# Optimization experiments

Hardware: AMD Instinct MI355X
Metric: run time of the kernel (lower is better)

The kernel has to match this reference:

```python
"""Two consecutive layers of a hybrid diffusion / flow-matching backbone over latent tokens, with context tokens as an un-noised prefix of the same trunk.

Inputs:
  x      (BATCH, SEQ, D_MODEL)      noisy latent tokens of a flattened GRID_W-wide latent grid
  c      (BATCH, D_MODEL)           per-sample conditioning vector (timestep + pooled condition)
  ctx    (BATCH, CTX_LEN, D_MODEL)  context tokens (same layer weights, read only context)
  c_ctx  (D_MODEL,)                 learned constant conditioning vector for context tokens
  plus all layer parameters (see setup_inputs).
Output:
  (BATCH, SEQ, D_MODEL) latent stream after DEPTH layers.

Layer 2k  : parallel head groups [A dense GQA + qk-RMSNorm + 2-D axial rotary | B multi-head latent attention]
Layer 2k+1: parallel head groups [C windowed GQA (+-128) with sink logits + 2-D rotary | D 2-D neighbourhood attention]
Every layer: sandwich-normed adaLN-modulated token mixer, then sandwich-normed adaLN-modulated SwiGLU FFN.
"""
import jax
import jax.numpy as jnp
from jax import lax

D_MODEL = 2048
BATCH = 2
SEQ = 8192
DEPTH = 2

GRID_W = 64
CTX_LEN = 256
HEAD_DIM = 128
ROPE_BASE = 10000.0
EPS = 1e-6
Q_BLOCK = 128
NEG = -1e30

A_HEADS = 8
A_KV_HEADS = 2
B_HEADS = 8
B_Q_RANK = 512
B_KV_RANK = 512
B_NOPE = 128
B_ROPE = 64
B_V = 128
C_HEADS = 8
C_KV_HEADS = 2
C_WINDOW = 128
D_HEADS = 8
NA_KH = 8
NA_KW = 16

A_IN = (A_HEADS + 2 * A_KV_HEADS) * HEAD_DIM
B_IN = B_Q_RANK + B_KV_RANK + B_ROPE
AB_IN = A_IN + B_IN
AB_MIX = A_HEADS * HEAD_DIM + B_HEADS * B_V
C_IN = (C_HEADS + 2 * C_KV_HEADS) * HEAD_DIM
D_IN = 3 * D_HEADS * HEAD_DIM
CD_IN = C_IN + D_IN
CD_MIX = (C_HEADS + D_HEADS) * HEAD_DIM
D_FF = -(-8 * D_MODEL // (3 * 256)) * 256
N_AB = (DEPTH + 1) // 2
N_CD = DEPTH // 2


def rmsnorm(x, g):
    xf = x.astype(jnp.float32)
    xf = xf * lax.rsqrt(jnp.mean(xf * xf, axis=-1, keepdims=True) + EPS)
    return (xf * g.astype(jnp.float32)).astype(x.dtype)


def modulate(n, shift, scale):
    return n * (1 + scale) + shift


def swiglu(u, wg, wu, wd):
    return (jax.nn.silu(u @ wg) * (u @ wu)) @ wd


def rope_2d(n_tok, dim, dtype):
    t = jnp.arange(n_tok, dtype=jnp.int32)
    row = (t // GRID_W).astype(jnp.float32)
    col = (t % GRID_W).astype(jnp.float32)
    half = dim // 2
    inv_freq = ROPE_BASE ** (-jnp.arange(0, half, 2, dtype=jnp.float32) / half)
    ar = row[:, None] * inv_freq[None, :]
    ac = col[:, None] * inv_freq[None, :]
    ang = jnp.concatenate([ar, ar, ac, ac], axis=-1)
    return jnp.cos(ang).astype(dtype), jnp.sin(ang).astype(dtype)


def apply_rope(x, cos, sin):
    x1, x2, x3, x4 = jnp.split(x, 4, axis=-1)
    rot = jnp.concatenate([-x2, x1, -x4, x3], axis=-1)
    return x * cos[:, None, :] + rot * sin[:, None, :]


def softmax_attend(q, k, v, scale):
    s = jnp.einsum('bqgrd,bkgd->bgrqk', q, k, preferred_element_type=jnp.float32) * scale
    p = jax.nn.softmax(s, axis=-1).astype(v.dtype)
    return jnp.einsum('bgrqk,bkgd->bqgrd', p, v)


def dense_blocked(q, k, v, scale):
    B, L = q.shape[:2]
    nb = L // Q_BLOCK
    qb = jnp.moveaxis(q.reshape((B, nb, Q_BLOCK) + q.shape[2:]), 1, 0)
    ob = lax.map(lambda qi: softmax_attend(qi, k, v, scale), qb)
    return jnp.moveaxis(ob, 0, 1).reshape((B, L) + ob.shape[3:])


def qkv_heads(p, n_q, n_kv, qn, kn):
    B, L = p.shape[:2]
    q, k, v = jnp.split(p, [n_q * HEAD_DIM, (n_q + n_kv) * HEAD_DIM], axis=-1)
    q = rmsnorm(q.reshape(B, L, n_q, HEAD_DIM), qn)
    k = rmsnorm(k.reshape(B, L, n_kv, HEAD_DIM), kn)
    return q, k, v.reshape(B, L, n_kv, HEAD_DIM)


def mixer_a(p_lat, p_ctx, qn, kn, cos, sin, need_ctx):
    B, L = p_lat.shape[:2]
    n_ctx = p_ctx.shape[1]
    R = A_HEADS // A_KV_HEADS
    scale = HEAD_DIM ** -0.5
    qc, kc, vc = qkv_heads(p_ctx, A_HEADS, A_KV_HEADS, qn, kn)
    ql, kl, vl = qkv_heads(p_lat, A_HEADS, A_KV_HEADS, qn, kn)
    ql = apply_rope(ql, cos, sin)
    kl = apply_rope(kl, cos, sin)
    k_all = jnp.concatenate([kc, kl], axis=1)
    v_all = jnp.concatenate([vc, vl], axis=1)
    o_lat = dense_blocked(ql.reshape(B, L, A_KV_HEADS, R, HEAD_DIM), k_all, v_all, scale).reshape(B, L, A_HEADS * HEAD_DIM)
    o_ctx = None
    if need_ctx:
        o_ctx = softmax_attend(qc.reshape(B, n_ctx, A_KV_HEADS, R, HEAD_DIM), kc, vc, scale).reshape(B, n_ctx, A_HEADS * HEAD_DIM)
    return o_lat, o_ctx


def mla_heads(p, qa_n, kva_n, w_uq, w_ukv, rope):
    B, L = p.shape[:2]
    cq, ckv, kr = jnp.split(p, [B_Q_RANK, B_Q_RANK + B_KV_RANK], axis=-1)
    q = (rmsnorm(cq, qa_n) @ w_uq).reshape(B, L, B_HEADS, B_NOPE + B_ROPE)
    kv = (rmsnorm(ckv, kva_n) @ w_ukv).reshape(B, L, B_HEADS, B_NOPE + B_V)
    q_nope, q_rope = jnp.split(q, [B_NOPE], axis=-1)
    k_nope, v = jnp.split(kv, [B_NOPE], axis=-1)
    kr = kr[:, :, None, :]
    if rope is not None:
        q_rope = apply_rope(q_rope, rope[0], rope[1])
        kr = apply_rope(kr, rope[0], rope[1])
    q = jnp.concatenate([q_nope, q_rope], axis=-1)[:, :, :, None, :]
    k = jnp.concatenate([k_nope, jnp.broadcast_to(kr, (B, L, B_HEADS, B_ROPE))], axis=-1)
    return q, k, v


def mixer_b(p_lat, p_ctx, qa_n, kva_n, w_uq, w_ukv, cos, sin, need_ctx):
    B, L = p_lat.shape[:2]
    n_ctx = p_ctx.shape[1]
    scale = (B_NOPE + B_ROPE) ** -0.5
    qc, kc, vc = mla_heads(p_ctx, qa_n, kva_n, w_uq, w_ukv, None)
    ql, kl, vl = mla_heads(p_lat, qa_n, kva_n, w_uq, w_ukv, (cos, sin))
    k_all = jnp.concatenate([kc, kl], axis=1)
    v_all = jnp.concatenate([vc, vl], axis=1)
    o_lat = dense_blocked(ql, k_all, v_all, scale).reshape(B, L, B_HEADS * B_V)
    o_ctx = None
    if need_ctx:
        o_ctx = softmax_attend(qc, kc, vc, scale).reshape(B, n_ctx, B_HEADS * B_V)
    return o_lat, o_ctx


def mixer_c(p_lat, p_ctx, qn, kn, sink, cos, sin, need_ctx):
    B, L = p_lat.shape[:2]
    n_ctx = p_ctx.shape[1]
    G, R = C_KV_HEADS, C_HEADS // C_KV_HEADS
    nb = L // Q_BLOCK
    scale = HEAD_DIM ** -0.5
    sink_gr = sink.reshape(G, R).astype(jnp.float32)
    qc, kc, vc = qkv_heads(p_ctx, C_HEADS, C_KV_HEADS, qn, kn)
    ql, kl, vl = qkv_heads(p_lat, C_HEADS, C_KV_HEADS, qn, kn)
    ql = apply_rope(ql, cos, sin)
    kl = apply_rope(kl, cos, sin)
    qb = ql.reshape(B, nb, Q_BLOCK, G, R, HEAD_DIM)

    def band(t):
        tp = jnp.pad(t, ((0, 0), (Q_BLOCK, Q_BLOCK), (0, 0), (0, 0)))
        tb = tp.reshape(B, nb + 2, Q_BLOCK, G, HEAD_DIM)
        return jnp.concatenate([tb[:, :-2], tb[:, 1:-1], tb[:, 2:]], axis=2)

    kb, vb = band(kl), band(vl)
    n_idx = jnp.arange(nb)[:, None, None]
    qpos = n_idx * Q_BLOCK + jnp.arange(Q_BLOCK)[None, :, None]
    kpos = (n_idx - 1) * Q_BLOCK + jnp.arange(3 * Q_BLOCK)[None, None, :]
    valid = (jnp.abs(kpos - qpos) <= C_WINDOW) & (kpos >= 0) & (kpos < L)
    s_win = jnp.einsum('bnqgrd,bnkgd->bngrqk', qb, kb, preferred_element_type=jnp.float32) * scale
    s_win = jnp.where(valid[None, :, None, None], s_win, NEG)
    s_ctx = jnp.einsum('bnqgrd,bkgd->bngrqk', qb, kc, preferred_element_type=jnp.float32) * scale
    s_sink = jnp.broadcast_to(sink_gr[None, None, :, :, None, None], s_ctx.shape[:-1] + (1,))
    p = jax.nn.softmax(jnp.concatenate([s_ctx, s_win, s_sink], axis=-1), axis=-1).astype(vb.dtype)
    o = (jnp.einsum('bngrqk,bkgd->bnqgrd', p[..., :n_ctx], vc)
         + jnp.einsum('bngrqk,bnkgd->bnqgrd', p[..., n_ctx:n_ctx + 3 * Q_BLOCK], vb))
    o_lat = o.reshape(B, L, C_HEADS * HEAD_DIM)
    o_ctx = None
    if need_ctx:
        qcg = qc.reshape(B, n_ctx, G, R, HEAD_DIM)
        s = jnp.einsum('bqgrd,bkgd->bgrqk', qcg, kc, preferred_element_type=jnp.float32) * scale
        s_sink_c = jnp.broadcast_to(sink_gr[None, :, :, None, None], s.shape[:-1] + (1,))
        pc = jax.nn.softmax(jnp.concatenate([s, s_sink_c], axis=-1), axis=-1)[..., :n_ctx].astype(vc.dtype)
        o_ctx = jnp.einsum('bgrqk,bkgd->bqgrd', pc, vc).reshape(B, n_ctx, C_HEADS * HEAD_DIM)
    return o_lat, o_ctx


def mixer_d(p_lat, p_ctx, qn, kn, rpb, need_ctx):
    B, L = p_lat.shape[:2]
    n_ctx = p_ctx.shape[1]
    rows = L // GRID_W
    kh = min(NA_KH, rows)
    scale = HEAD_DIM ** -0.5
    qc, kc, vc = qkv_heads(p_ctx, D_HEADS, D_HEADS, qn, kn)
    ql, kl, vl = qkv_heads(p_lat, D_HEADS, D_HEADS, qn, kn)
    grid = (B, rows, GRID_W, D_HEADS, HEAD_DIM)
    qg, kg, vg = ql.reshape(grid), kl.reshape(grid), vl.reshape(grid)
    cols = jnp.arange(GRID_W)
    col_start = jnp.clip(cols - NA_KW // 2, 0, GRID_W - NA_KW)
    col_idx = col_start[:, None] + jnp.arange(NA_KW)[None, :]
    bias_cols = rpb[:, :, col_idx - cols[:, None] + NA_KW - 1].astype(jnp.float32)

    def row_block(args):
        qr, r = args
        rs = jnp.clip(r - kh // 2, 0, rows - kh)
        kq = lax.dynamic_slice_in_dim(kg, rs, kh, axis=1)[:, :, col_idx]
        vq = lax.dynamic_slice_in_dim(vg, rs, kh, axis=1)[:, :, col_idx]
        s_nb = jnp.einsum('bchd,bicjhd->bhcij', qr, kq, preferred_element_type=jnp.float32) * scale
        di = rs + jnp.arange(kh) - r
        s_nb = s_nb + jnp.transpose(bias_cols[:, di + NA_KH - 1], (0, 2, 1, 3))[None]
        s_ctx = jnp.einsum('bchd,bkhd->bhck', qr, kc, preferred_element_type=jnp.float32) * scale
        s = jnp.concatenate([s_ctx, s_nb.reshape(B, D_HEADS, GRID_W, kh * NA_KW)], axis=-1)
        p = jax.nn.softmax(s, axis=-1).astype(vq.dtype)
        p_nb = p[..., n_ctx:].reshape(B, D_HEADS, GRID_W, kh, NA_KW)
        return (jnp.einsum('bhck,bkhd->bchd', p[..., :n_ctx], vc)
                + jnp.einsum('bhcij,bicjhd->bchd', p_nb, vq))

    o = lax.map(row_block, (jnp.moveaxis(qg, 1, 0), jnp.arange(rows)))
    o_lat = jnp.moveaxis(o, 0, 1).reshape(B, L, D_HEADS * HEAD_DIM)
    o_ctx = None
    if need_ctx:
        o_ctx = softmax_attend(qc[:, :, :, None, :], kc, vc, scale).reshape(B, n_ctx, D_HEADS * HEAD_DIM)
    return o_lat, o_ctx


def setup_inputs(seed: int = 0) -> dict:
    key = jax.random.key(seed)
    ks = iter(jax.random.split(key, 32))
    f32 = jnp.float32

    def nrm(shape, s=1.0):
        return jax.random.normal(next(ks), shape, f32) * s

    def gain(shape):
        return 1.0 + nrm(shape, 0.02)

    D = D_MODEL
    return {
        'x': nrm((BATCH, SEQ, D)),
        'c': nrm((BATCH, D)),
        'ctx': nrm((BATCH, CTX_LEN, D)),
        'c_ctx': nrm((D,)),
        'w_mod': nrm((DEPTH, D, 6 * D), D ** -0.5),
        'b_mod': nrm((DEPTH, 6 * D), 0.02),
        'g_mix_pre': gain((DEPTH, D)),
        'g_mix_post': gain((DEPTH, D)),
        'g_ffn_pre': gain((DEPTH, D)),
        'g_ffn_post': gain((DEPTH, D)),
        'w_gate': nrm((DEPTH, D, D_FF), D ** -0.5),
        'w_up': nrm((DEPTH, D, D_FF), D ** -0.5),
        'w_down': nrm((DEPTH, D_FF, D), D_FF ** -0.5),
        'ab_w_in': nrm((N_AB, D, AB_IN), D ** -0.5),
        'ab_w_out': nrm((N_AB, AB_MIX, D), AB_MIX ** -0.5),
        'a_q_norm': gain((N_AB, HEAD_DIM)),
        'a_k_norm': gain((N_AB, HEAD_DIM)),
        'b_q_norm': gain((N_AB, B_Q_RANK)),
        'b_kv_norm': gain((N_AB, B_KV_RANK)),
        'b_w_uq': nrm((N_AB, B_Q_RANK, B_HEADS * (B_NOPE + B_ROPE)), B_Q_RANK ** -0.5),
        'b_w_ukv': nrm((N_AB, B_KV_RANK, B_HEADS * (B_NOPE + B_V)), B_KV_RANK ** -0.5),
        'cd_w_in': nrm((N_CD, D, CD_IN), D ** -0.5),
        'cd_w_out': nrm((N_CD, CD_MIX, D), CD_MIX ** -0.5),
        'c_q_norm': gain((N_CD, HEAD_DIM)),
        'c_k_norm': gain((N_CD, HEAD_DIM)),
        'c_sink': nrm((N_CD, C_HEADS), 0.5),
        'd_q_norm': gain((N_CD, HEAD_DIM)),
        'd_k_norm': gain((N_CD, HEAD_DIM)),
        'd_rpb': nrm((N_CD, D_HEADS, 2 * NA_KH - 1, 2 * NA_KW - 1), 0.1),
    }


def reference(x, c, ctx, c_ctx, w_mod, b_mod, g_mix_pre, g_mix_post, g_ffn_pre, g_ffn_post,
              w_gate, w_up, w_down, ab_w_in, ab_w_out, a_q_norm, a_k_norm, b_q_norm, b_kv_norm,
              b_w_uq, b_w_ukv, cd_w_in, cd_w_out, c_q_norm, c_k_norm, c_sink, d_q_norm, d_k_norm, d_rpb):
    L = x.shape[1]
    cos_h, sin_h = rope_2d(L, HEAD_DIM, x.dtype)
    cos_r, sin_r = rope_2d(L, B_ROPE, x.dtype)
    h_lat, h_ctx = x, ctx
    for i in range(DEPTH):
        last = i == DEPTH - 1
        need_ctx = not last
        mod_lat = (jax.nn.silu(c) @ w_mod[i] + b_mod[i])[:, None, :]
        mod_ctx = (jax.nn.silu(c_ctx) @ w_mod[i] + b_mod[i])[None, None, :]
        sh1_l, sc1_l, gt1_l, sh2_l, sc2_l, gt2_l = jnp.split(mod_lat, 6, axis=-1)
        sh1_c, sc1_c, gt1_c, sh2_c, sc2_c, gt2_c = jnp.split(mod_ctx, 6, axis=-1)

        u_lat = modulate(rmsnorm(h_lat, g_mix_pre[i]), sh1_l, sc1_l)
        u_ctx = modulate(rmsnorm(h_ctx, g_mix_pre[i]), sh1_c, sc1_c)
        if i % 2 == 0:
            j = i // 2
            p_lat = u_lat @ ab_w_in[j]
            p_ctx = u_ctx @ ab_w_in[j]
            oa_l, oa_c = mixer_a(p_lat[..., :A_IN], p_ctx[..., :A_IN], a_q_norm[j], a_k_norm[j], cos_h, sin_h, need_ctx)
            ob_l, ob_c = mixer_b(p_lat[..., A_IN:], p_ctx[..., A_IN:], b_q_norm[j], b_kv_norm[j],
                                 b_w_uq[j], b_w_ukv[j], cos_r, sin_r, need_ctx)
            o_lat = jnp.concatenate([oa_l, ob_l], axis=-1) @ ab_w_out[j]
            if need_ctx:
                o_ctx = jnp.concatenate([oa_c, ob_c], axis=-1) @ ab_w_out[j]
        else:
            j = i // 2
            p_lat = u_lat @ cd_w_in[j]
            p_ctx = u_ctx @ cd_w_in[j]
            oc_l, oc_c = mixer_c(p_lat[..., :C_IN], p_ctx[..., :C_IN], c_q_norm[j], c_k_norm[j], c_sink[j],
                                 cos_h, sin_h, need_ctx)
            od_l, od_c = mixer_d(p_lat[..., C_IN:], p_ctx[..., C_IN:], d_q_norm[j], d_k_norm[j], d_rpb[j], need_ctx)
            o_lat = jnp.concatenate([oc_l, od_l], axis=-1) @ cd_w_out[j]
            if need_ctx:
                o_ctx = jnp.concatenate([oc_c, od_c], axis=-1) @ cd_w_out[j]
        h_lat = h_lat + gt1_l * rmsnorm(o_lat, g_mix_post[i])
        if need_ctx:
            h_ctx = h_ctx + gt1_c * rmsnorm(o_ctx, g_mix_post[i])

        f_lat = swiglu(modulate(rmsnorm(h_lat, g_ffn_pre[i]), sh2_l, sc2_l), w_gate[i], w_up[i], w_down[i])
        h_lat = h_lat + gt2_l * rmsnorm(f_lat, g_ffn_post[i])
        if need_ctx:
            f_ctx = swiglu(modulate(rmsnorm(h_ctx, g_ffn_pre[i]), sh2_c, sc2_c), w_gate[i], w_up[i], w_down[i])
            h_ctx = h_ctx + gt2_c * rmsnorm(f_ctx, g_ffn_post[i])
    return h_lat
```

## Files before the change

### kernel.hip

```cpp
#include <hip/hip_runtime.h>
#include <hip/hip_cooperative_groups.h>
#include <cstdio>
#include <cstdint>
namespace cg = cooperative_groups;
__device__ __forceinline__ int fresh_tid() { int t = threadIdx.x; asm volatile("" : "+v"(t)); return t; }
namespace pg8 {
#define PG8_LAS __attribute__((address_space(3)))
typedef unsigned short bf16_t;
typedef short bf16x8 __attribute__((ext_vector_type(8)));
typedef float f32x4 __attribute__((ext_vector_type(4)));
typedef unsigned u32x4 __attribute__((ext_vector_type(4)));
constexpr int BM = 256, BK = 64, HALF = 128, HTB = HALF * BK * 2  , STAGE_BYTES = 8 * HTB, NXCD = 8, WGM = 8;

__host__ __device__ __forceinline__ int lds_byte(int r, int c) { const int st = (r >> 4) * 2 + (c >> 5), rr = r & 15, cc = c & 31, ob = rr * 64 + cc * 2; return st * 1024 + (ob ^ (((ob >> 9) & 1) << 5)); }
__host__ __device__ __forceinline__ void stage_rc(int b, int& R, int& C) { const int st = b / 1024, sb = b % 1024, swz = sb ^ (((sb >> 9) & 1) << 5); R = (st >> 1) * 16 + swz / 64; C = (st & 1) * 32 + (swz % 64) / 2; }
__host__ __device__ __forceinline__ int perm32(int rho) { const int n = rho >> 4, i = rho & 15; return 8 * (i >> 2) + 4 * n + (i & 3); }

struct Unit { int pm, pn; };
struct Gemm { const bf16_t* A; const bf16_t* Bt; int M, N, K, lda; };

struct StaticOrder {
    int nM, nN, nwg, G, c;
    __host__ __device__ void init(int M, int N, int G_, int c_) { nM = M / BM; nN = N / BM; nwg = nM * nN; G = G_; c = c_; }
    __host__ __device__ bool next(int i, Unit& u) const {
        const long L = (long)i * G + c; if (L >= nwg) return false;
        int wgid = (int)L; { const int q = nwg / NXCD, r = nwg % NXCD, xcd = wgid % NXCD, off = wgid / NXCD; wgid = (xcd < r ? xcd * (q + 1) : r * (q + 1) + (xcd - r) * q) + off; }
        const int nig = WGM * nN, gid = wgid / nig, fm = gid * WGM, gsz = (nM - fm) < WGM ? (nM - fm) : WGM;
        u.pm = fm + ((wgid % nig) % gsz); u.pn = (wgid % nig) / gsz; return true;
    }
    __device__ __forceinline__ void a_ready(const Unit&) const {}
    __device__ __forceinline__ void done(const Unit&) const {}
};


__device__ __forceinline__ unsigned cvt_pk_bf16(float lo, float hi) { unsigned r; asm volatile("v_cvt_pk_bf16_f32 %0, %1, %2" : "=v"(r) : "v"(lo), "v"(hi)); return r; }
struct EpiBf16 {
    static constexpr bool PERM = true, AFTER_DRAIN = false;
    bf16_t* O; int ldc;
    __device__ __forceinline__ void operator()(const f32x4 (&acc)[2][2][4][2], const Unit& u, int wr, int wc, int fr, int fq) const {
        const int row0 = u.pm * BM + wr * 64 + fr, col0 = u.pn * BM + wc * 32 + 8 * fq;
#pragma unroll
        for (int ai = 0; ai < 2; ++ai)
#pragma unroll
            for (int m = 0; m < 4; ++m) { bf16_t* rowp = O + (size_t)(row0 + ai * HALF + m * 16) * ldc + col0;
#pragma unroll
                for (int bj = 0; bj < 2; ++bj) { const f32x4 v0 = acc[ai][bj][m][0], v1 = acc[ai][bj][m][1];
                    u32x4 w; w.x = cvt_pk_bf16(v0[0], v0[1]); w.y = cvt_pk_bf16(v0[2], v0[3]); w.z = cvt_pk_bf16(v1[0], v1[1]); w.w = cvt_pk_bf16(v1[2], v1[3]);
                    *(u32x4*)(rowp + bj * HALF) = w; } }
    }
};
struct EpiF32 {
    static constexpr bool PERM = false, AFTER_DRAIN = false;
    float* O; int ldc;
    __device__ __forceinline__ void operator()(const f32x4 (&acc)[2][2][4][2], const Unit& u, int wr, int wc, int fr, int fq) const {
        const int row0 = u.pm * BM + wr * 64 + fr, col0 = u.pn * BM + wc * 32 + 4 * fq;
#pragma unroll
        for (int ai = 0; ai < 2; ++ai)
#pragma unroll
            for (int m = 0; m < 4; ++m) { float* rowp = O + (size_t)(row0 + ai * HALF + m * 16) * ldc + col0;
#pragma unroll
                for (int bj = 0; bj < 2; ++bj)
#pragma unroll
                    for (int n = 0; n < 2; ++n) *(f32x4*)(rowp + bj * HALF + n * 16) = acc[ai][bj][m][n]; }
    }
};
__device__ __forceinline__ float silu_mul(float g, float u) { return g * __builtin_amdgcn_rcpf(1.0f + __builtin_amdgcn_exp2f(-1.4426950408889634f * g)) * u; }
struct EpiSwiglu {
    static constexpr bool PERM = true, AFTER_DRAIN = false;
    bf16_t* O; int ldc;
    __device__ __forceinline__ void operator()(const f32x4 (&acc)[2][2][4][2], const Unit& u, int wr, int wc, int fr, int fq) const {
        const int row0 = u.pm * BM + wr * 64 + fr, col0 = u.pn * HALF + wc * 32 + 8 * fq;
#pragma unroll
        for (int ai = 0; ai < 2; ++ai)
#pragma unroll
            for (int m = 0; m < 4; ++m) { bf16_t* rowp = O + (size_t)(row0 + ai * HALF + m * 16) * ldc + col0;
                const f32x4 g0 = acc[ai][0][m][0], g1 = acc[ai][0][m][1], u0 = acc[ai][1][m][0], u1 = acc[ai][1][m][1];
                u32x4 w; w.x = cvt_pk_bf16(silu_mul(g0[0], u0[0]), silu_mul(g0[1], u0[1])); w.y = cvt_pk_bf16(silu_mul(g0[2], u0[2]), silu_mul(g0[3], u0[3]));
                w.z = cvt_pk_bf16(silu_mul(g1[0], u1[0]), silu_mul(g1[1], u1[1])); w.w = cvt_pk_bf16(silu_mul(g1[2], u1[2]), silu_mul(g1[3], u1[3]));
                *(u32x4*)rowp = w; }
    }
};

template <class Epi, class Sched, bool ALIGN_EPI = false, bool SP2 = false>
__device__ __forceinline__ void gemm_phase(PG8_LAS unsigned char* lds, const Gemm g, const Sched& S, const Epi& E) {
    const int tid = fresh_tid(), wid = __builtin_amdgcn_readfirstlane(tid >> 6), lane = tid & 63, wr = wid >> 2, wc = wid & 3, fr = lane & 15, fq = lane >> 4;
    const int K = g.K, nt = K / BK;
    unsigned voffA[2], voffB[2];
#pragma unroll
    for (int i = 0; i < 2; ++i) { int R, C; stage_rc(tid * 16 + i * 8192, R, C); const int Rb = Epi::PERM ? ((R & ~31) + perm32(R & 31)) : R;
        voffA[i] = (unsigned)(R * g.lda + C) * 2u; voffB[i] = (unsigned)(Rb * K + C) * 2u; }
    const size_t kstep = (size_t)(BK * 2);
    const size_t hstepA = (size_t)HALF * g.lda * 2, hstepB = (size_t)HALF * K * 2;
    const size_t tstepA = 2 * hstepA, tstepB = 2 * hstepB;
    const unsigned ldsw = (unsigned)wid * 1024u;
    const int aoff = lds_byte(wr * 64 + fr, fq * 8), boff = lds_byte(wc * 32 + fr, fq * 8);
#define PG8_SA(b, h) (((b) * 2 + (h)) * HTB)
#define PG8_SB(b, h) ((4 + (b) * 2 + (h)) * HTB)
#define PG8_STAGE(bufoff, gbase, voff) do { _Pragma("unroll") for (int _i = 0; _i < 2; ++_i) \
        __builtin_amdgcn_global_load_lds((const unsigned*)((const char*)(gbase) + (voff)[_i]), (PG8_LAS unsigned*)(lds + (bufoff) + ldsw + _i * 8192), 16, 0, 0); } while (0)
#define PG8_LDA(dst, b, h) do { _Pragma("unroll") for (int m = 0; m < 4; ++m) _Pragma("unroll") for (int k = 0; k < 2; ++k) dst[m][k] = *(const PG8_LAS bf16x8*)(lds + PG8_SA(b, h) + aoff + m * 2048 + k * 1024); } while (0)
#define PG8_LDB(dst, b, h) do { _Pragma("unroll") for (int n = 0; n < 2; ++n) _Pragma("unroll") for (int k = 0; k < 2; ++k) dst[n][k] = *(const PG8_LAS bf16x8*)(lds + PG8_SB(b, h) + boff + n * 2048 + k * 1024); } while (0)
#define PG8_MMA(ai, bj, At, Bt) do { __builtin_amdgcn_s_setprio(1); _Pragma("unroll") for (int m = 0; m < 4; ++m) _Pragma("unroll") for (int n = 0; n < 2; ++n) _Pragma("unroll") for (int k = 0; k < 2; ++k) \
        acc[ai][bj][m][n] = __builtin_amdgcn_mfma_f32_16x16x32_bf16(Bt[n][k], At[m][k], acc[ai][bj][m][n], 0, 0, 0); __builtin_amdgcn_s_setprio(0); } while (0)
#define PG8_WAIT_V(n) asm volatile("s_waitcnt vmcnt(" #n ")" ::: "memory")
#define PG8_WAIT_L(n) asm volatile("s_waitcnt lgkmcnt(" #n ")" ::: "memory")
#define PG8_BAR __builtin_amdgcn_s_barrier()
#define PG8_SCHED __builtin_amdgcn_sched_barrier(0)
    Unit cur, nxt; int ui = 0;
    if (!S.next(0, cur)) return;
    f32x4 acc[2][2][4][2];
#pragma unroll
    for (int a = 0; a < 2; ++a)
#pragma unroll
        for (int b = 0; b < 2; ++b)
#pragma unroll
            for (int m = 0; m < 4; ++m)
#pragma unroll
                for (int n = 0; n < 2; ++n) acc[a][b][m][n] = (f32x4){0.f, 0.f, 0.f, 0.f};
    bf16x8 At[4][2], B0[2][2], B1[2][2];
    const char* cA = (const char*)g.A + (size_t)cur.pm * tstepA; const char* cB = (const char*)g.Bt + (size_t)cur.pn * tstepB;
    S.a_ready(cur);
    if constexpr (SP2) {
        PG8_STAGE(PG8_SB(0, 0), cB, voffB); PG8_STAGE(PG8_SB(0, 1), cB + hstepB, voffB); PG8_STAGE(PG8_SA(0, 0), cA, voffA); PG8_STAGE(PG8_SA(0, 1), cA + hstepA, voffA);
        if (wr == 1) PG8_BAR;
        PG8_WAIT_V(2); PG8_BAR;
        PG8_STAGE(PG8_SB(1, 0), cB + kstep, voffB); PG8_STAGE(PG8_SA(1, 0), cA + kstep, voffA); PG8_STAGE(PG8_SB(1, 1), cB + hstepB + kstep, voffB);
        PG8_WAIT_V(6); PG8_BAR;
    } else {
        PG8_STAGE(PG8_SB(0, 0), cB, voffB); PG8_STAGE(PG8_SA(0, 0), cA, voffA); PG8_STAGE(PG8_SB(0, 1), cB + hstepB, voffB); PG8_STAGE(PG8_SA(0, 1), cA + hstepA, voffA);
        if (wr == 1) PG8_BAR;
        PG8_WAIT_V(4); PG8_BAR;
        PG8_STAGE(PG8_SB(1, 0), cB + kstep, voffB); PG8_STAGE(PG8_SA(1, 0), cA + kstep, voffA); PG8_STAGE(PG8_SB(1, 1), cB + hstepB + kstep, voffB);
        PG8_WAIT_V(6); PG8_BAR;
    }
    for (;;) {
        const bool has_next = S.next(ui + 1, nxt);
        const char* nA = has_next ? (const char*)g.A + (size_t)nxt.pm * tstepA : cA; const char* nB = has_next ? (const char*)g.Bt + (size_t)nxt.pn * tstepB : cB;
        for (int t = 0; t < nt; t += 2) {
            const bool last = (t == nt - 2);
            const char* a1 = cA + (size_t)(t + 1) * kstep;
            const char* a2 = last ? nA : cA + (size_t)(t + 2) * kstep; const char* b2 = last ? nB : cB + (size_t)(t + 2) * kstep;
            const char* a3 = a2 + kstep; const char* b3 = b2 + kstep;
            if (last && has_next) S.a_ready(nxt);
            if constexpr (SP2) {
            PG8_LDB(B0, 0, 0); PG8_LDB(B1, 0, 1); PG8_SCHED; PG8_LDA(At, 0, 0); PG8_STAGE(PG8_SA(1, 1), a1 + hstepA, voffA);
            PG8_WAIT_V(8); PG8_WAIT_L(0); PG8_BAR; PG8_MMA(0, 0, At, B0); PG8_MMA(0, 1, At, B1); PG8_BAR; PG8_SCHED;
            PG8_LDA(At, 0, 1); PG8_STAGE(PG8_SB(0, 0), b2, voffB); PG8_STAGE(PG8_SB(0, 1), b2 + hstepB, voffB); PG8_STAGE(PG8_SA(0, 0), a2, voffA);
            PG8_WAIT_V(8); PG8_WAIT_L(0); PG8_BAR; PG8_MMA(1, 0, At, B0); PG8_MMA(1, 1, At, B1); PG8_BAR; PG8_SCHED;
            PG8_LDB(B0, 1, 0); PG8_LDB(B1, 1, 1); PG8_SCHED; PG8_LDA(At, 1, 0); PG8_STAGE(PG8_SA(0, 1), a2 + hstepA, voffA);
            PG8_WAIT_V(8); PG8_WAIT_L(0); PG8_BAR; PG8_MMA(0, 0, At, B0); PG8_MMA(0, 1, At, B1); PG8_BAR; PG8_SCHED;
            PG8_LDA(At, 1, 1); PG8_STAGE(PG8_SB(1, 0), b3, voffB); PG8_STAGE(PG8_SB(1, 1), b3 + hstepB, voffB); PG8_STAGE(PG8_SA(1, 0), a3, voffA);
            PG8_WAIT_V(8); PG8_WAIT_L(0); PG8_BAR; PG8_MMA(1, 0, At, B0); PG8_MMA(1, 1, At, B1); PG8_BAR; PG8_SCHED;
            } else {
            PG8_LDB(B0, 0, 0); PG8_SCHED; PG8_LDA(At, 0, 0); PG8_STAGE(PG8_SA(1, 1), a1 + hstepA, voffA);
            PG8_WAIT_L(8); PG8_BAR; PG8_WAIT_L(0); PG8_MMA(0, 0, At, B0); PG8_BAR; PG8_SCHED;
            PG8_LDB(B1, 0, 1); PG8_STAGE(PG8_SB(0, 0), b2, voffB);
            PG8_BAR; PG8_WAIT_L(0); PG8_MMA(0, 1, At, B1); PG8_BAR;
            PG8_LDA(At, 0, 1); PG8_STAGE(PG8_SA(0, 0), a2, voffA);
            PG8_BAR; PG8_WAIT_L(0); PG8_MMA(1, 0, At, B0); PG8_BAR; PG8_SCHED;
            PG8_STAGE(PG8_SB(0, 1), b2 + hstepB, voffB);
            PG8_WAIT_V(6); PG8_BAR; PG8_MMA(1, 1, At, B1); PG8_BAR;
            PG8_LDB(B0, 1, 0); PG8_SCHED; PG8_LDA(At, 1, 0); PG8_STAGE(PG8_SA(0, 1), a2 + hstepA, voffA);
            PG8_WAIT_L(8); PG8_BAR; PG8_WAIT_L(0); PG8_MMA(0, 0, At, B0); PG8_BAR; PG8_SCHED;
            PG8_LDB(B1, 1, 1); PG8_STAGE(PG8_SB(1, 0), b3, voffB);
            PG8_BAR; PG8_WAIT_L(0); PG8_MMA(0, 1, At, B1); PG8_BAR;
            PG8_LDA(At, 1, 1); PG8_STAGE(PG8_SA(1, 0), a3, voffA);
            PG8_BAR; PG8_WAIT_L(0); PG8_MMA(1, 0, At, B0); PG8_BAR; PG8_SCHED;
            PG8_STAGE(PG8_SB(1, 1), b3 + hstepB, voffB);
            PG8_WAIT_V(6); PG8_BAR; PG8_MMA(1, 1, At, B1); PG8_BAR;
            }
        }
        if constexpr (ALIGN_EPI) { if (wr == 0) PG8_BAR; }
        if constexpr (!Epi::AFTER_DRAIN) { E(acc, cur, wr, wc, fr, fq); S.done(cur); }
        if (!has_next) break;
#pragma unroll
        for (int a = 0; a < 2; ++a)
#pragma unroll
            for (int b = 0; b < 2; ++b)
#pragma unroll
                for (int m = 0; m < 4; ++m)
#pragma unroll
                    for (int n = 0; n < 2; ++n) acc[a][b][m][n] = (f32x4){0.f, 0.f, 0.f, 0.f};
        cur = nxt; cA = nA; cB = nB; ++ui;
        if constexpr (ALIGN_EPI) { if (wr == 1) PG8_BAR; }
    }
    PG8_WAIT_V(0);
    if constexpr (!ALIGN_EPI) { if (wr == 0) PG8_BAR; }
    PG8_BAR;
    if constexpr (Epi::AFTER_DRAIN) { E.fused(acc, cur, wr, wc, fr, fq, lds, wid, lane); S.done(cur); }
#undef PG8_SA
#undef PG8_SB
#undef PG8_STAGE
#undef PG8_LDA
#undef PG8_LDB
#undef PG8_MMA
#undef PG8_WAIT_V
#undef PG8_WAIT_L
#undef PG8_BAR
#undef PG8_SCHED
}
}
namespace att {
typedef unsigned short bf16;
typedef short bf16x8 __attribute__((ext_vector_type(8)));
typedef short s16x4 __attribute__((ext_vector_type(4)));
typedef float f32x16 __attribute__((ext_vector_type(16)));
typedef unsigned u32x4 __attribute__((ext_vector_type(4)));
constexpr int NW = 8, QBLK = 32, KVBLK = 64;
constexpr int SHM_V = KVBLK * 128 * 2;
#define SBAR() __builtin_amdgcn_sched_barrier(0)
__device__ __forceinline__ int crow(int r, int hi) { return (r & 3) + 8 * (r >> 2) + 4 * hi; }
__device__ __forceinline__ unsigned cvtpk(float lo, float hi) { unsigned r; asm volatile("v_cvt_pk_bf16_f32 %0, %1, %2" : "=v"(r) : "v"(lo), "v"(hi)); return r; }

struct Args {
  const bf16* Q; const bf16* K; const bf16* K2; const bf16* V; bf16* O;
  int ldq, ldk, ldk2, ldv, ldo;
  int NT, nctx, ctx_row0, lat_row0;
  float C, thr_raw;
  int qpos0, kpos0;
  float sink_l2;
  int r0, klo;
  const float* rpb; float inv_scale;
};

__device__ __forceinline__ void partialSM(f32x16& p0, f32x16& p1, float& m_reg, float& mn, float& alpha, const float C, const float thr_raw) {
  float pmax = p0[0];
#pragma unroll
  for (int r = 1; r < 16; ++r) pmax = fmaxf(pmax, p0[r]);
#pragma unroll
  for (int r = 0; r < 16; ++r) pmax = fmaxf(pmax, p1[r]);
  { auto rr = __builtin_amdgcn_permlane32_swap(__float_as_uint(pmax), __float_as_uint(pmax), false, false);
    pmax = fmaxf(__uint_as_float(rr[0]), __uint_as_float(rr[1])); }
  if (__builtin_expect(__all(pmax - m_reg <= thr_raw), 1)) { mn = m_reg; alpha = 1.f; }
  else { mn = fmaxf(m_reg, pmax); alpha = __builtin_amdgcn_exp2f((m_reg - mn) * C); m_reg = mn; }
  const float mnC = -mn * C;
#pragma unroll
  for (int r = 0; r < 16; ++r) p0[r] = fmaf(p0[r], C, mnC);
#pragma unroll
  for (int r = 0; r < 16; ++r) p1[r] = fmaf(p1[r], C, mnC);
#pragma unroll
  for (int r = 0; r < 16; ++r) p0[r] = __builtin_amdgcn_exp2f(p0[r]);
}
__device__ __forceinline__ void finishSM(f32x16& p0, f32x16& p1, float alpha, float& l_reg, bf16x8& pa0, bf16x8& pa1, bf16x8& pa2, bf16x8& pa3) {
#pragma unroll
  for (int r = 0; r < 16; ++r) p1[r] = __builtin_amdgcn_exp2f(p1[r]);
  float ps = 0;
#pragma unroll
  for (int r = 0; r < 16; ++r) ps += p0[r];
#pragma unroll
  for (int r = 0; r < 16; ++r) ps += p1[r];
  { auto rr = __builtin_amdgcn_permlane32_swap(__float_as_uint(ps), __float_as_uint(ps), false, false);
    ps = __uint_as_float(rr[0]) + __uint_as_float(rr[1]); }
  l_reg = l_reg * alpha + ps;
#define PK4(P, BASE, OUT) do { unsigned a0 = cvtpk(P[BASE + 0], P[BASE + 1]), a1 = cvtpk(P[BASE + 2], P[BASE + 3]);   \
    unsigned b0 = cvtpk(P[BASE + 4], P[BASE + 5]), b1 = cvtpk(P[BASE + 6], P[BASE + 7]);                              \
    auto r0 = __builtin_amdgcn_permlane32_swap(a0, b0, false, false); auto r1 = __builtin_amdgcn_permlane32_swap(a1, b1, false, false); \
    u32x4 w = {r0[0], r1[0], r0[1], r1[1]}; OUT = *reinterpret_cast<bf16x8*>(&w); } while (0)
  PK4(p0, 0, pa0); PK4(p0, 8, pa1); PK4(p1, 0, pa2); PK4(p1, 8, pa3);
#undef PK4
}
template <int DQ> __device__ __forceinline__ int kswz(int row, int colB) { return row * (DQ * 2) + (colB ^ ((row & 7) << 4)); }
template <int DQ> __device__ __forceinline__ void qkt(f32x16& p0, f32x16& p1, const char* Ks, const bf16x8* qr, int r32, int hi) {
  p0 = f32x16{}; p1 = f32x16{};
#pragma unroll
  for (int d0 = 0; d0 < DQ / 16; ++d0) { const int cb = (d0 * 16 + hi * 8) * 2;
    const bf16x8 b0 = *reinterpret_cast<const bf16x8*>(Ks + kswz<DQ>(r32, cb));
    const bf16x8 b1 = *reinterpret_cast<const bf16x8*>(Ks + kswz<DQ>(32 + r32, cb));
    p0 = __builtin_amdgcn_mfma_f32_32x32x16_bf16(b0, qr[d0], p0, 0, 0, 0);
    p1 = __builtin_amdgcn_mfma_f32_32x32x16_bf16(b1, qr[d0], p1, 0, 0, 0); }
}
__device__ __forceinline__ int v_st(int k, int c) { const int kk = (k & ~0xC) | ((k & 4) << 1) | ((k & 8) >> 1); return ((kk >> 3) * 4 + (c >> 5)) * 512 + ((kk & 7) * 32 + (c & 31)) * 2; }
__device__ __forceinline__ int v_rd_base(int lane) { return ((lane & 3) << 3) | (((lane >> 2) & 3) << 6) | (((lane >> 4) & 1) << 5) | (((lane >> 5) & 1) << 8); }
constexpr int v_rd_off(int d0, int ks, int half) { return d0 * 512 + ks * 4096 + half * 2048; }
template <int OFF> __device__ __forceinline__ s16x4 tr_read(int vb) {
  s16x4 r; asm volatile("ds_read_b64_tr_b16 %0, %1 offset:%2" : "=&v"(r) : "v"(vb), "i"(OFF) : "memory"); return r;
}
template <int D0> __device__ __forceinline__ void pv_one(f32x16& od, int vb, bf16x8 pa0, bf16x8 pa1, bf16x8 pa2, bf16x8 pa3) {
  const s16x4 l0 = tr_read<v_rd_off(D0, 0, 0)>(vb), h0 = tr_read<v_rd_off(D0, 0, 1)>(vb), l1 = tr_read<v_rd_off(D0, 1, 0)>(vb), h1 = tr_read<v_rd_off(D0, 1, 1)>(vb);
  const s16x4 l2 = tr_read<v_rd_off(D0, 2, 0)>(vb), h2 = tr_read<v_rd_off(D0, 2, 1)>(vb), l3 = tr_read<v_rd_off(D0, 3, 0)>(vb), h3 = tr_read<v_rd_off(D0, 3, 1)>(vb);
  asm volatile("s_waitcnt lgkmcnt(0)" ::: "memory"); SBAR();
#define PK(L, H) (bf16x8){L[0], L[1], L[2], L[3], H[0], H[1], H[2], H[3]}
  od = __builtin_amdgcn_mfma_f32_32x32x16_bf16(pa0, PK(l0, h0), od, 0, 0, 0);
  od = __builtin_amdgcn_mfma_f32_32x32x16_bf16(pa1, PK(l1, h1), od, 0, 0, 0);
  od = __builtin_amdgcn_mfma_f32_32x32x16_bf16(pa2, PK(l2, h2), od, 0, 0, 0);
  od = __builtin_amdgcn_mfma_f32_32x32x16_bf16(pa3, PK(l3, h3), od, 0, 0, 0);
#undef PK
}
__device__ __forceinline__ void pv_d0(f32x16* o, int vb, bf16x8 pa0, bf16x8 pa1, bf16x8 pa2, bf16x8 pa3) {
  pv_one<0>(o[0], vb, pa0, pa1, pa2, pa3); pv_one<1>(o[1], vb, pa0, pa1, pa2, pa3); pv_one<2>(o[2], vb, pa0, pa1, pa2, pa3); pv_one<3>(o[3], vb, pa0, pa1, pa2, pa3);
}
template <int MODE> __device__ __forceinline__ void maskf(f32x16& p0, f32x16& p1, int t, const Args& a, int wid, int r32, int hi, const float* bias_lds) {
  if constexpr (MODE == 0) { return; }
  else {
    if (t < a.nctx) return;
    if constexpr (MODE == 1) {
      const int kb = a.kpos0 + (t - a.nctx) * 64, qw = a.qpos0 + wid * 32;
      if (kb + 63 - qw <= 128 && qw + 31 - kb <= 128) return;
      const int q = qw + r32;
#pragma unroll
      for (int r = 0; r < 16; ++r) { const int d0 = kb + crow(r, hi) - q, d1 = d0 + 32;
        if (d0 > 128 || d0 < -128) p0[r] = -1e30f;
        if (d1 > 128 || d1 < -128) p1[r] = -1e30f; }
    } else {
      const int kr = a.klo + (t - a.nctx), rq = a.r0 + (wid >> 1);
      const int rs = min(max(rq - 4, 0), 120);
      if (kr < rs || kr >= rs + 8) {
#pragma unroll
        for (int r = 0; r < 16; ++r) { p0[r] = -1e30f; p1[r] = -1e30f; }
        return; }
      const int c = (wid & 1) * 32 + r32, cs = min(max(c - 8, 0), 48);
      int cb = 4 * hi - c + 63, vb = 4 * hi - cs;
      asm volatile("" : "+v"(cb), "+v"(vb));
      const float* bp = bias_lds + (kr - rq + 7) * 128 + cb;
#pragma unroll
      for (int r = 0; r < 16; ++r) { const int k0 = (r & 3) + 8 * (r >> 2), k1 = k0 + 32;
        const float b0 = bp[k0], b1 = bp[k1];
        p0[r] = ((unsigned)(k0 + vb) < 16u) ? fmaf(b0, a.inv_scale, p0[r]) : -1e30f;
        p1[r] = ((unsigned)(k1 + vb) < 16u) ? fmaf(b1, a.inv_scale, p1[r]) : -1e30f;
        if ((r & 3) == 3) SBAR(); }
    }
  }
}

template <int DQ, int MODE>
__device__ __forceinline__ void attn_unit(const Args& a, char* lds) {
  constexpr int SHM_K = KVBLK * DQ * 2, NQ = DQ / 16, SDEPTH = (DQ == 192 || MODE == 2) ? 1 : 2;
  const int tid = fresh_tid(), wid = tid >> 6, lane = tid & 63, r32 = lane & 31, hi = lane >> 5;
  char* V_lds = lds; char* K_lds = lds + 2 * SHM_V;
  float* ws = (float*)(lds + 2 * SHM_V + 2 * SHM_K) + wid * 64; float* li_l = ws; float* al_l = ws + 32;
  float* bias_l = (float*)(lds + 2 * SHM_V + 2 * SHM_K + 2048);
  if constexpr (MODE == 2) { if (tid < 465) bias_l[(tid / 31) * 128 + 48 + (tid % 31)] = a.rpb[tid]; }
  float m_reg = -1e30f, l_reg = 0; f32x16 o[4] = {}; bf16x8 qr[NQ];
  const float C = a.C, thr_raw = a.thr_raw;
  const bf16* Qw = a.Q + (long)(wid * QBLK + r32) * a.ldq + hi * 8;
#pragma unroll
  for (int d0 = 0; d0 < NQ; ++d0) qr[d0] = *reinterpret_cast<const bf16x8*>(Qw + d0 * 16);
  const int sr = tid >> 4, sc = (tid & 15) * 8, vst0 = v_st(sr, sc), vst1 = v_st(32 + sr, sc);
  const int sr2 = tid >> 3, sc2 = (tid & 7) * 8;
  const int vb0 = (int)(uintptr_t)V_lds + v_rd_base(lane);
  struct { bf16x8 vs0, vs1, ks0, ks1, ks2; } sr_[SDEPTH];
  const int vo0 = sr * a.ldv + sc, vo1 = (32 + sr) * a.ldv + sc, ko0 = sr * a.ldk + sc, ko1 = (32 + sr) * a.ldk + sc, ko2 = sr2 * a.ldk2 + sc2;
#define KROW(t) ((t) < a.nctx ? a.ctx_row0 + 64 * (t) : a.lat_row0 + 64 * ((t) - a.nctx))
#define SLOAD(i, t) do { const long kr_ = KROW(t); const bf16* vp_ = a.V + kr_ * a.ldv; const bf16* kp_ = a.K + kr_ * a.ldk; \
    sr_[i].vs0 = *reinterpret_cast<const bf16x8*>(vp_ + vo0); sr_[i].vs1 = *reinterpret_cast<const bf16x8*>(vp_ + vo1); \
    sr_[i].ks0 = *reinterpret_cast<const bf16x8*>(kp_ + ko0); sr_[i].ks1 = *reinterpret_cast<const bf16x8*>(kp_ + ko1); \
    if constexpr (DQ == 192) sr_[i].ks2 = *reinterpret_cast<const bf16x8*>(a.K2 + kr_ * a.ldk2 + ko2); } while (0)
#define SWRITE(b, i) do { *(bf16x8*)(V_lds + (b) * SHM_V + vst0) = sr_[i].vs0; *(bf16x8*)(V_lds + (b) * SHM_V + vst1) = sr_[i].vs1; \
    *(bf16x8*)(K_lds + (b) * SHM_K + kswz<DQ>(sr, sc * 2)) = sr_[i].ks0; *(bf16x8*)(K_lds + (b) * SHM_K + kswz<DQ>(32 + sr, sc * 2)) = sr_[i].ks1; \
    if constexpr (DQ == 192) *(bf16x8*)(K_lds + (b) * SHM_K + kswz<DQ>(sr2, 256 + sc2 * 2)) = sr_[i].ks2; } while (0)
#define SWAIT() do { if constexpr (SDEPTH == 1) asm volatile("s_waitcnt vmcnt(0)" ::: "memory"); else asm volatile("s_waitcnt vmcnt(4)" ::: "memory"); } while (0)
#define RESC(al) do { if (__any((al) < 1.f)) { if (hi == 0) al_l[r32] = (al); asm volatile("s_waitcnt lgkmcnt(0)" ::: "memory"); \
    _Pragma("unroll") for (int d = 0; d < 4; ++d) _Pragma("unroll") for (int r = 0; r < 16; ++r) o[d][r] *= al_l[crow(r, hi)]; } } while (0)
  f32x16 pA0, pA1, pB0, pB1; float mnA, mnB, alA, alB; bf16x8 pa0, pa1, pa2, pa3; const int NT = a.NT;
  constexpr int SE = 0, SO = SDEPTH - 1;
  SLOAD(SE, 0); asm volatile("s_waitcnt vmcnt(0)" ::: "memory"); SWRITE(0, SE); __syncthreads();
  qkt<DQ>(pA0, pA1, K_lds, qr, r32, hi); maskf<MODE>(pA0, pA1, 0, a, wid, r32, hi, bias_l); partialSM(pA0, pA1, m_reg, mnA, alA, C, thr_raw);
  SLOAD(SO, 1); if constexpr (SDEPTH == 2) { if (2 < NT) SLOAD(SE, 2); }
  SWAIT(); SWRITE(1, SO); __syncthreads();
  for (int j = 1; j + 1 < NT; j += 2) {
    SBAR(); qkt<DQ>(pB0, pB1, K_lds + SHM_K, qr, r32, hi); maskf<MODE>(pB0, pB1, j, a, wid, r32, hi, bias_l);
    finishSM(pA0, pA1, alA, l_reg, pa0, pa1, pa2, pa3); SBAR();
    SLOAD(SO, j + SDEPTH); SBAR();
    pv_d0(o, vb0, pa0, pa1, pa2, pa3); partialSM(pB0, pB1, m_reg, mnB, alB, C, thr_raw);
    __syncthreads(); SWAIT(); SWRITE(0, SE);
    RESC(alB); __syncthreads();
    SBAR(); qkt<DQ>(pA0, pA1, K_lds, qr, r32, hi); maskf<MODE>(pA0, pA1, j + 1, a, wid, r32, hi, bias_l);
    finishSM(pB0, pB1, alB, l_reg, pa0, pa1, pa2, pa3); SBAR();
    if (SDEPTH == 1 || j + 3 < NT) SLOAD(SE, j + 1 + SDEPTH); SBAR();
    pv_d0(o, vb0 + SHM_V, pa0, pa1, pa2, pa3); partialSM(pA0, pA1, m_reg, mnA, alA, C, thr_raw);
    __syncthreads(); SWAIT(); SWRITE(1, SO);
    RESC(alA); __syncthreads();
  }
  SBAR(); qkt<DQ>(pB0, pB1, K_lds + SHM_K, qr, r32, hi); maskf<MODE>(pB0, pB1, NT - 1, a, wid, r32, hi, bias_l);
  finishSM(pA0, pA1, alA, l_reg, pa0, pa1, pa2, pa3); SBAR();
  pv_d0(o, vb0, pa0, pa1, pa2, pa3); partialSM(pB0, pB1, m_reg, mnB, alB, C, thr_raw);
  __syncthreads(); RESC(alB);
  finishSM(pB0, pB1, alB, l_reg, pa0, pa1, pa2, pa3); SBAR();
  pv_d0(o, vb0 + SHM_V, pa0, pa1, pa2, pa3);
  if constexpr (MODE == 1) l_reg += __builtin_amdgcn_exp2f(a.sink_l2 - m_reg * C);
  if (hi == 0) li_l[r32] = l_reg; asm volatile("s_waitcnt lgkmcnt(0)" ::: "memory");
  float rli[16];
#pragma unroll
  for (int r = 0; r < 16; ++r) rli[r] = __builtin_amdgcn_rcpf(li_l[crow(r, hi)]);
  bf16* Ow = a.O + (long)(wid * QBLK) * a.ldo;
#pragma unroll
  for (int r = 0; r < 16; ++r) { const int orow = crow(r, hi);
#pragma unroll
    for (int d0 = 0; d0 < 4; ++d0) { const float v = o[d0][r] * rli[r]; unsigned u = __float_as_uint(v); u = (u + 0x7fffu + ((u >> 16) & 1u)) >> 16; Ow[(long)orow * a.ldo + d0 * 32 + r32] = (bf16)u; } }
  __syncthreads();
#undef KROW
#undef SLOAD
#undef SWRITE
#undef SWAIT
#undef RESC
}
#undef SBAR
}
#define LAS __attribute__((address_space(3)))
typedef unsigned short bf16;
typedef float f32x4 __attribute__((ext_vector_type(4)));
typedef unsigned v4u __attribute__((ext_vector_type(4)));
typedef unsigned v2u __attribute__((ext_vector_type(2)));
constexpr int NWAVES = 8, NTHR = 512;
constexpr int DM = 2048, SEQ = 8192, NCTX = 256, MLAT = 2 * SEQ, MALL = MLAT + 2 * NCTX, DFF = 5632;
constexpr int N_IN0 = 2816, N_IN1 = 4608, N_UQ = 1536, N_UKV = 2048, N_GU = 2 * DFF;
constexpr float EPS = 1e-6f;
constexpr size_t MiB = 1u << 20;
constexpr size_t WS_MOD = 0, WS_BAR = 512 * 1024, BAR_BYTES = 16384;
constexpr size_t WS_WIN0 = 1 * MiB, WS_WUQ = WS_WIN0 + 11 * MiB, WS_WUKV = WS_WUQ + 2 * MiB, WS_WOUT0 = WS_WUKV + 2 * MiB, WS_WIN1 = WS_WOUT0 + 8 * MiB, WS_WOUT1 = WS_WIN1 + 18 * MiB,
                 WS_WGU = WS_WOUT1 + 8 * MiB, WS_WD = WS_WGU + 88 * MiB, WS_HCTX = WS_WD + 44 * MiB;
constexpr size_t WS_UO = WS_HCTX + 4 * MiB;
constexpr size_t WS_OB = WS_UO + 66 * MiB;
constexpr size_t WS_BIG = WS_UO + 132 * MiB;
constexpr size_t WS_QB = WS_BIG + 91 * MiB, WS_KVB = WS_BIG + 141 * MiB, WS_UB = WS_BIG + 149 * MiB, WS_END = WS_BIG + 215 * MiB;
static_assert((size_t)MALL * DM * 2 == 66 * MiB && (size_t)MALL * N_IN0 * 2 <= 91 * MiB && (size_t)MALL * N_UQ * 2 <= 50 * MiB && (size_t)MALL * N_IN1 * 2 <= 149 * MiB && (size_t)MALL * DFF * 2 <= 215 * MiB, "ws map");

__device__ __forceinline__ unsigned f2bf(float f) { unsigned u = __builtin_bit_cast(unsigned, f); return (u + 0x7fffu + ((u >> 16) & 1u)) >> 16; }
__device__ __forceinline__ unsigned pk2(float lo, float hi) { return f2bf(lo) | (f2bf(hi) << 16); }
__device__ __forceinline__ float bf2f(bf16 v) { return __uint_as_float(((unsigned)v) << 16); }
__device__ __forceinline__ float wave_sum(float v, int lane) {
#pragma unroll
    for (int o = 1; o < 64; o <<= 1) v += __int_as_float(__builtin_amdgcn_ds_bpermute((lane ^ o) << 2, __float_as_int(v)));
    return v;
}
__device__ __forceinline__ float silu_f(float x) { return x / (1.0f + __expf(-x)); }

#define GAS __attribute__((address_space(1)))
#define XB_TMO      128
#define XB_XCNT(j)  (256  + 64 * (j))
#define XB_XSUB(j)  (1280 + 64 * (j))
#define XB_XGEN(j)  (2304 + 64 * (j))
#define XB_TOP      3328
#define XB_TOPGEN   3392
#define XCD_BAR_WORDS 3456
#define XB_SPIN_CAP (1u << 18)

__device__ __forceinline__ unsigned xb_ld(unsigned* p)              { return __hip_atomic_load(p, __ATOMIC_RELAXED, __HIP_MEMORY_SCOPE_AGENT); }
__device__ __forceinline__ unsigned xb_add(unsigned* p, unsigned v) { return __hip_atomic_fetch_add(p, v, __ATOMIC_RELAXED, __HIP_MEMORY_SCOPE_AGENT); }
__device__ __forceinline__ unsigned xb_xcc_id() { return (unsigned)__builtin_amdgcn_s_getreg((3 << 11) | 20) & 0xFu; }
#define XB_SPIN(cond, bar) do { unsigned _sp = 0; while (cond) { __builtin_amdgcn_s_sleep(1); \
    if ((++_sp & 255u) == 0u) { if (xb_ld(&(bar)[XB_TMO])) break; if (_sp > XB_SPIN_CAP) { atomicAdd(&(bar)[XB_TMO], 1u); break; } } } } while (0)

struct XcdBarrier {
    unsigned* bar; unsigned x;
    volatile LAS unsigned* st;
};

__device__ __forceinline__ XcdBarrier xcd_barrier_post(unsigned* bar, volatile LAS unsigned* st) {
    XcdBarrier b; b.bar = bar; b.x = xb_xcc_id(); b.st = st;
    if (threadIdx.x == 0) (void)xb_add(&bar[XB_XCNT(b.x)], 1u);
    return b;
}
__device__ __forceinline__ void xcd_barrier_complete(unsigned* bar, unsigned x, unsigned& nloc, unsigned& nx) {
    const unsigned G = gridDim.x * gridDim.y * gridDim.z;
    unsigned sum, cnt, mine, sp = 0u;
    for (;;) {
        sum = 0u; cnt = 0u; mine = 0u;
#pragma unroll
        for (unsigned j = 0; j < 16; ++j) { const unsigned c = xb_ld(&bar[XB_XCNT(j)]); sum += c; cnt += (c > 0u) ? 1u : 0u; mine = (j == x) ? c : mine; }
        if (sum == G) break;
        __builtin_amdgcn_s_sleep(1);
        if ((++sp & 255u) == 0u) { if (xb_ld(&bar[XB_TMO])) break; if (sp > XB_SPIN_CAP) { atomicAdd(&bar[XB_TMO], 1u); break; } }
    }
    nloc = mine > 0u ? mine : 1u; nx = cnt > 0u ? cnt : 1u;
}

__device__ __forceinline__ void xcd_barrier(const XcdBarrier& b) {
    asm volatile("s_waitcnt vmcnt(0)" ::: "memory");
    __syncthreads();
    if (threadIdx.x == 0) {
        unsigned* bar = b.bar;
        __builtin_amdgcn_s_waitcnt(0);
        unsigned nloc = b.st[0], nx = b.st[1];
        if (nloc == 0u) { xcd_barrier_complete(bar, b.x, nloc, nx); b.st[0] = nloc; b.st[1] = nx; }
        const unsigned old = xb_add(&bar[XB_XSUB(b.x)], 1u);
        const unsigned gen = old / nloc;
        if (old + 1u == (gen + 1u) * nloc) {
            __builtin_amdgcn_fence(__ATOMIC_RELEASE, "agent");
            asm volatile("s_waitcnt vmcnt(0)" ::: "memory");
            const unsigned og = xb_add(&bar[XB_TOP], 1u);
            const unsigned tg = og / nx;
            if (og + 1u == (tg + 1u) * nx) xb_add(&bar[XB_TOPGEN], 1u);
            else XB_SPIN(xb_ld(&bar[XB_TOPGEN]) == tg, bar);
            __builtin_amdgcn_fence(__ATOMIC_ACQUIRE, "agent");
            xb_add(&bar[XB_XGEN(b.x)], 1u);
            asm volatile("s_waitcnt vmcnt(0)" ::: "memory");
        } else {
            XB_SPIN(xb_ld(&bar[XB_XGEN(b.x)]) == gen, bar);
            __builtin_amdgcn_fence(__ATOMIC_ACQUIRE, "agent");
            asm volatile("s_waitcnt vmcnt(0)" ::: "memory");
        }
    }
    __syncthreads();
}

struct KArgs { const float* in[29]; float* out; unsigned char* ws; };
typedef const __attribute__((address_space(4))) KArgs* KAP;
__device__ __forceinline__ KAP kargs() { KAP p = (KAP)__builtin_amdgcn_kernarg_segment_ptr(); asm volatile("" : "+s"(p)); return p; }

__device__ __forceinline__ void transpose_item(const float* W, int K, int N, bf16* WT, int k0, int n0, int drow0, LAS float* scr, int lane) {
#pragma unroll 8
    for (int i = 0; i < 32; ++i) { const int kk = 2 * i + (lane >> 5); scr[kk * 33 + (lane & 31)] = W[(size_t)(k0 + kk) * N + n0 + (lane & 31)]; }
    asm volatile("s_waitcnt lgkmcnt(0)" ::: "memory");
    const int c = lane & 7;
#pragma unroll
    for (int j = 0; j < 4; ++j) { const int n = (lane >> 3) + 8 * j; const LAS float* s = scr + (8 * c) * 33 + n;
        v4u o; o.x = pk2(s[0 * 33], s[1 * 33]); o.y = pk2(s[2 * 33], s[3 * 33]); o.z = pk2(s[4 * 33], s[5 * 33]); o.w = pk2(s[6 * 33], s[7 * 33]);
        *(v4u*)(WT + (size_t)(drow0 + n) * K + k0 + 8 * c) = o; }
    asm volatile("s_waitcnt lgkmcnt(0)" ::: "memory");
}
__device__ __forceinline__ bool conv_matrix(int& it, const float* W, int K, int N, bf16* WT, int mode, LAS float* scr, int lane) {
    const int nblk = N / 32, items = (K / 64) * nblk;
    if (it >= items) { it -= items; return false; }
    const int kb = it / nblk, nb = it % nblk, n0 = 32 * nb;
    const int drow0 = mode == 0 ? n0 : ((n0 >> 7) * 256 + (mode == 2 ? 128 : 0) + (n0 & 127));
    transpose_item(W, K, N, WT, 64 * kb, n0, drow0, scr, lane);
    return true;
}
__device__ __forceinline__ void p0_weights(KAP a, LAS unsigned char* lds, int gw, int NGW, int wave, int lane) {
    LAS float* scr = (LAS float*)(lds + wave * 8704);
    unsigned char* ws = a->ws;
    constexpr int I_TOTAL = (2048 / 64) * (2624 / 32) + (512 / 64) * (1536 / 32) + (512 / 64) * (2048 / 32) + 2 * (2048 / 64) * (2048 / 32) + (2048 / 64) * (4608 / 32)
                          + 4 * (2048 / 64) * (DFF / 32) + 2 * (DFF / 64) * (2048 / 32);
    for (int item = gw; item < I_TOTAL; item += NGW) {
        int it = item;
        if (conv_matrix(it, a->in[13], 2048, 2624, (bf16*)(ws + WS_WIN0), 0, scr, lane)) continue;
        if (conv_matrix(it, a->in[19], 512, 1536, (bf16*)(ws + WS_WUQ), 0, scr, lane)) continue;
        if (conv_matrix(it, a->in[20], 512, 2048, (bf16*)(ws + WS_WUKV), 0, scr, lane)) continue;
        if (conv_matrix(it, a->in[14], 2048, 2048, (bf16*)(ws + WS_WOUT0), 0, scr, lane)) continue;
        if (conv_matrix(it, a->in[21], 2048, 4608, (bf16*)(ws + WS_WIN1), 0, scr, lane)) continue;
        if (conv_matrix(it, a->in[22], 2048, 2048, (bf16*)(ws + WS_WOUT1), 0, scr, lane)) continue;
        if (conv_matrix(it, a->in[10], 2048, DFF, (bf16*)(ws + WS_WGU), 1, scr, lane)) continue;
        if (conv_matrix(it, a->in[10] + (size_t)2048 * DFF, 2048, DFF, (bf16*)(ws + WS_WGU + 44 * MiB), 1, scr, lane)) continue;
        if (conv_matrix(it, a->in[11], 2048, DFF, (bf16*)(ws + WS_WGU), 2, scr, lane)) continue;
        if (conv_matrix(it, a->in[11] + (size_t)2048 * DFF, 2048, DFF, (bf16*)(ws + WS_WGU + 44 * MiB), 2, scr, lane)) continue;
        if (conv_matrix(it, a->in[12], DFF, 2048, (bf16*)(ws + WS_WD), 0, scr, lane)) continue;
        conv_matrix(it, a->in[12] + (size_t)2048 * DFF, DFF, 2048, (bf16*)(ws + WS_WD + 22 * MiB), 0, scr, lane);
    }
}
__device__ __forceinline__ void p0_mod(KAP a, LAS unsigned char* lds, int tid) {
    LAS float* sv = (LAS float*)lds;
    LAS float* red = (LAS float*)(lds + 24576);
    const int blk = blockIdx.x; if (blk >= 256) return;
    const int layer = blk >> 7, col0 = (blk & 127) * 96;
    for (int i = tid; i < 3 * 2048; i += NTHR) { const int v = i >> 11, k = i & 2047; const float x = v < 2 ? a->in[1][v * 2048 + k] : a->in[3][k]; sv[i] = silu_f(x); }
    __syncthreads();
    const int c4 = tid % 24, ks = tid / 24;
    if (ks < 21) {
        const float* W = a->in[4] + (size_t)layer * 2048 * 12288 + col0 + 4 * c4;
        f32x4 a0 = {0, 0, 0, 0}, a1 = a0, a2 = a0;
#pragma unroll 4
        for (int k = ks; k < 2048; k += 21) { const f32x4 w = *(const f32x4*)(W + (size_t)k * 12288); a0 += w * sv[k]; a1 += w * sv[2048 + k]; a2 += w * sv[4096 + k]; }
        LAS float* r = red + ks * 288 + 4 * c4;
        *(LAS f32x4*)(r) = a0; *(LAS f32x4*)(r + 96) = a1; *(LAS f32x4*)(r + 192) = a2;
    }
    __syncthreads();
    if (tid < 288) { float s = 0.f;
        for (int q = 0; q < 21; ++q) s += red[q * 288 + tid];
        const int v = tid / 96, j = tid % 96;
        ((float*)(a->ws + WS_MOD))[(size_t)(layer * 3 + v) * 12288 + col0 + j] = s + a->in[5][layer * 12288 + col0 + j]; }
    __syncthreads();
}
__device__ __forceinline__ void store_u(bf16* urow, int lane, const f32x4 (&v)[8], float rstd, const float* g, const float* sh, const float* sc) {
#pragma unroll
    for (int j = 0; j < 8; ++j) { const int ci = 256 * j + 4 * lane; const f32x4 g4 = *(const f32x4*)(g + ci), s4 = *(const f32x4*)(sc + ci), h4 = *(const f32x4*)(sh + ci);
        const f32x4 t = (v[j] * rstd * g4) * (1.0f + s4) + h4; v2u w; w.x = pk2(t[0], t[1]); w.y = pk2(t[2], t[3]); *(v2u*)(urow + ci) = w; }
}
__device__ __forceinline__ void pass_pre(const float* hlat, const float* hctx, const float* g, const float* mod, int sh_off, int sc_off, bf16* U, int nrows, int gw, int NGW, int lane) {
    for (int m = gw; m < nrows; m += NGW) {
        const float* src = m < MLAT ? hlat + (size_t)m * DM : hctx + (size_t)(m - MLAT) * DM; const float* mv = mod + (m < MLAT ? (m >> 13) : 2) * 12288;
        f32x4 v[8]; float ss = 0.f;
#pragma unroll
        for (int j = 0; j < 8; ++j) { v[j] = *(const f32x4*)(src + 256 * j + 4 * lane); ss += (v[j][0] * v[j][0] + v[j][1] * v[j][1]) + (v[j][2] * v[j][2] + v[j][3] * v[j][3]); }
        const float rstd = rsqrtf(wave_sum(ss, lane) * (1.0f / DM) + EPS);
        store_u(U + (size_t)m * DM, lane, v, rstd, g, mv + sh_off, mv + sc_off);
    }
}
__device__ __forceinline__ void pass_post(const float* o, const float* hlat, const float* hctx, float* olat, float* octx, const float* gpost, const float* mod, int gt_off,
                                          const float* gpre, const float* modu, int sh_off, int sc_off, bf16* U, int nrows, int gw, int NGW, int lane) {
    for (int m = gw; m < nrows; m += NGW) {
        const float* hs = m < MLAT ? hlat + (size_t)m * DM : hctx + (size_t)(m - MLAT) * DM; float* hd = m < MLAT ? olat + (size_t)m * DM : octx + (size_t)(m - MLAT) * DM;
        const float* mv = mod + (m < MLAT ? (m >> 13) : 2) * 12288; const float* orow = o + (size_t)m * DM;
        f32x4 v[8]; float ss = 0.f;
#pragma unroll
        for (int j = 0; j < 8; ++j) { v[j] = *(const f32x4*)(orow + 256 * j + 4 * lane); ss += (v[j][0] * v[j][0] + v[j][1] * v[j][1]) + (v[j][2] * v[j][2] + v[j][3] * v[j][3]); }
        const float rstd = rsqrtf(wave_sum(ss, lane) * (1.0f / DM) + EPS); float s2 = 0.f;
#pragma unroll
        for (int j = 0; j < 8; ++j) { const int ci = 256 * j + 4 * lane; const f32x4 g4 = *(const f32x4*)(gpost + ci), t4 = *(const f32x4*)(mv + gt_off + ci), h4 = *(const f32x4*)(hs + ci);
            v[j] = h4 + t4 * (v[j] * rstd * g4); *(f32x4*)(hd + ci) = v[j]; s2 += (v[j][0] * v[j][0] + v[j][1] * v[j][1]) + (v[j][2] * v[j][2] + v[j][3] * v[j][3]); }
        if (U) { const float* mu = modu + (m < MLAT ? (m >> 13) : 2) * 12288; const float rstd2 = rsqrtf(wave_sum(s2, lane) * (1.0f / DM) + EPS); store_u(U + (size_t)m * DM, lane, v, rstd2, gpre, mu + sh_off, mu + sc_off); }
    }
}
__device__ __forceinline__ void rope_cs(float pos, int j, float inv_nf, float& cs, float& sn) {
    const float inv_freq = __builtin_amdgcn_exp2f(-(float)j * inv_nf * 13.287712379549449f);
    float rev = pos * inv_freq * 0.15915494309189535f; rev -= rintf(rev);
    sn = __builtin_amdgcn_sinf(rev); cs = __builtin_amdgcn_cosf(rev);
}
__device__ __forceinline__ void head128(bf16* hp, const float* gain, bool rope, float prow, float pcol, int lane) {
    const int j = lane & 31, s = lane >> 5, ia = 64 * s + j, ib = ia + 32;
    float x = bf2f(hp[ia]), y = bf2f(hp[ib]);
    const float rstd = rsqrtf(wave_sum(x * x + y * y, lane) * (1.0f / 128.0f) + EPS);
    x = x * rstd * gain[ia]; y = y * rstd * gain[ib];
    if (rope) { float cs, sn; rope_cs(s ? pcol : prow, j, 1.0f / 32.0f, cs, sn); const float nx = x * cs - y * sn, ny = y * cs + x * sn; x = nx; y = ny; }
    hp[ia] = (bf16)f2bf(x); hp[ib] = (bf16)f2bf(y);
}
__device__ __forceinline__ void rope64(bf16* p, float prow, float pcol, int l32) {
    const int j = l32 & 15, s = (l32 >> 4) & 1, ia = 32 * s + j, ib = ia + 16;
    const float x = bf2f(p[ia]), y = bf2f(p[ib]); float cs, sn; rope_cs(s ? pcol : prow, j, 1.0f / 16.0f, cs, sn);
    p[ia] = (bf16)f2bf(x * cs - y * sn); p[ib] = (bf16)f2bf(y * cs + x * sn);
}
__device__ __forceinline__ void norm512(bf16* p, const float* gain, int lane) {
    const v4u raw = *(const v4u*)(p + 8 * lane); float x[8];
#pragma unroll
    for (int i = 0; i < 4; ++i) { x[2 * i] = __uint_as_float(raw[i] << 16); x[2 * i + 1] = __uint_as_float(raw[i] & 0xffff0000u); }
    float ss = 0.f;
#pragma unroll
    for (int i = 0; i < 8; ++i) ss += x[i] * x[i];
    const float rstd = rsqrtf(wave_sum(ss, lane) * (1.0f / 512.0f) + EPS);
    const f32x4 g0 = *(const f32x4*)(gain + 8 * lane), g1 = *(const f32x4*)(gain + 8 * lane + 4);
    v4u w; w.x = pk2(x[0] * rstd * g0[0], x[1] * rstd * g0[1]); w.y = pk2(x[2] * rstd * g0[2], x[3] * rstd * g0[3]); w.z = pk2(x[4] * rstd * g1[0], x[5] * rstd * g1[1]); w.w = pk2(x[6] * rstd * g1[2], x[7] * rstd * g1[3]);
    *(v4u*)(p + 8 * lane) = w;
}
__device__ __forceinline__ void prep_ab(bf16* P, const float* aqn, const float* akn, const float* bqn, const float* bkvn, int gw, int NGW, int lane) {
    for (int m = gw; m < MALL; m += NGW) {
        bf16* row = P + (size_t)m * N_IN0; const bool lat = m < MLAT; const int t = m & (SEQ - 1); const float pr = (float)(t >> 6), pc = (float)(t & 63);
        for (int h = 0; h < 8; ++h) head128(row + h * 128, aqn, lat, pr, pc, lane);
        for (int h = 0; h < 2; ++h) head128(row + 1024 + h * 128, akn, lat, pr, pc, lane);
        norm512(row + 1536, bqn, lane); norm512(row + 2048, bkvn, lane);
        if (lat && lane < 32) rope64(row + 2560, pr, pc, lane);
    }
}
__device__ __forceinline__ void prep_qb(bf16* QB, int gw, int NGW, int lane) {
    for (int m = gw; m < MLAT; m += NGW) {
        bf16* row = QB + (size_t)m * N_UQ; const int t = m & (SEQ - 1); const float pr = (float)(t >> 6), pc = (float)(t & 63);
#pragma unroll
        for (int i = 0; i < 4; ++i) rope64(row + (2 * i + (lane >> 5)) * 192 + 128, pr, pc, lane & 31);
    }
}
__device__ __forceinline__ void prep_cd(bf16* P, const float* cqn, const float* ckn, const float* dqn, const float* dkn, int gw, int NGW, int lane) {
    for (int m = gw; m < MALL; m += NGW) {
        bf16* row = P + (size_t)m * N_IN1; const bool lat = m < MLAT; const int t = m & (SEQ - 1); const float pr = (float)(t >> 6), pc = (float)(t & 63);
        if (lat) for (int h = 0; h < 8; ++h) head128(row + h * 128, cqn, true, pr, pc, lane);
        for (int h = 0; h < 2; ++h) head128(row + 1024 + h * 128, ckn, lat, pr, pc, lane);
        if (lat) for (int h = 0; h < 8; ++h) head128(row + 1536 + h * 128, dqn, false, 0.f, 0.f, lane);
        for (int h = 0; h < 8; ++h) head128(row + 2560 + h * 128, dkn, false, 0.f, 0.f, lane);
    }
}
constexpr float LOG2E = 1.4426950408889634f;
__device__ __forceinline__ void attn_phase_ab(const bf16* P0, const bf16* QB, const bf16* KVB, bf16* OB, char* lds) {
    const int c = blockIdx.x, G = gridDim.x;
    for (int id = c; id < 1024 + 32; id += G) {
        att::Args a{};
        int mixer, b, h, qrow0, NT;
        if (id < 1024) { const int rnd = id >> 8, cc = id & 255; mixer = rnd >> 1; b = rnd & 1; h = cc & 7; qrow0 = b * SEQ + (cc >> 3) * 256; NT = 132; }
        else { const int cc = id - 1024; mixer = cc >> 4; b = (cc >> 3) & 1; h = cc & 7; qrow0 = MLAT + b * NCTX; NT = 4; }
        a.NT = NT; a.nctx = 4; a.ctx_row0 = MLAT + b * NCTX; a.lat_row0 = b * SEQ; a.ldo = DM;
        if (mixer == 0) {
            a.Q = P0 + (size_t)qrow0 * N_IN0 + h * 128; a.ldq = N_IN0; a.K = P0 + 1024 + (h >> 2) * 128; a.ldk = N_IN0; a.K2 = nullptr; a.ldk2 = 0; a.V = P0 + 1280 + (h >> 2) * 128; a.ldv = N_IN0;
            a.O = OB + (size_t)qrow0 * DM + h * 128; const float scale = 0.08838834764831845f; a.C = scale * LOG2E; a.thr_raw = 8.0f / scale;

#ifndef DIS_A
            att::attn_unit<128, 0>(a, lds);
#endif

        } else {
            a.Q = QB + (size_t)qrow0 * N_UQ + h * 192; a.ldq = N_UQ; a.K = KVB + h * 256; a.ldk = N_UKV; a.K2 = P0 + 2560; a.ldk2 = N_IN0; a.V = KVB + h * 256 + 128; a.ldv = N_UKV;
            a.O = OB + (size_t)qrow0 * DM + 1024 + h * 128; const float scale = 0.07216878364870322f; a.C = scale * LOG2E; a.thr_raw = 8.0f / scale;

#ifndef DIS_B
            att::attn_unit<192, 0>(a, lds);
#endif

        }
    }
}
__device__ __forceinline__ void attn_phase_cd(const bf16* P1, bf16* OB, const float* sink, const float* rpb, char* lds) {
    const int c = blockIdx.x, G = gridDim.x;
    for (int id = c; id < 1024; id += G) {
        att::Args a{};
        const int rnd = id >> 8, cc = id & 255, mixer = rnd >> 1, b = rnd & 1, h = cc & 7, qb = cc >> 3, qrow0 = b * SEQ + qb * 256;
        a.nctx = 4; a.ctx_row0 = MLAT + b * NCTX; a.ldo = DM; a.ldq = a.ldk = a.ldv = N_IN1; a.K2 = nullptr; a.ldk2 = 0;
        const float scale = 0.08838834764831845f; a.C = scale * LOG2E; a.thr_raw = 8.0f / scale; a.inv_scale = 1.0f / scale;
        if (mixer == 0) {
            const int kbase = min(max(qb * 256 - 128, 0), SEQ - 512);
            a.NT = 12; a.lat_row0 = b * SEQ + kbase; a.qpos0 = qb * 256; a.kpos0 = kbase; a.sink_l2 = sink[h] * LOG2E;
            a.Q = P1 + (size_t)qrow0 * N_IN1 + h * 128; a.K = P1 + 1024 + (h >> 2) * 128; a.V = P1 + 1280 + (h >> 2) * 128; a.O = OB + (size_t)qrow0 * DM + h * 128;

#ifndef DIS_C
            att::attn_unit<128, 1>(a, lds);
#endif

        } else {
            const int r0 = qb * 4, klo = min(max(r0 - 4, 0), 116);
            a.NT = 16; a.lat_row0 = b * SEQ + klo * 64; a.r0 = r0; a.klo = klo; a.rpb = rpb + h * (15 * 31);
            a.Q = P1 + (size_t)qrow0 * N_IN1 + 1536 + h * 128; a.K = P1 + 2560 + h * 128; a.V = P1 + 3584 + h * 128; a.O = OB + (size_t)qrow0 * DM + 1024 + h * 128;

#ifndef DIS_D
            att::attn_unit<128, 2>(a, lds);
#endif

        }
    }
}

__global__ void __launch_bounds__(NTHR, 2) fwd_megakernel(KArgs args) {
    extern __shared__ __attribute__((aligned(16))) unsigned char lds[];
    cg::grid_group grid = cg::this_grid();
    LAS unsigned char* ldsl = (LAS unsigned char*)lds;
    const int G = gridDim.x, NGW = G * NWAVES;
#define PHASE_IDS() const int tid = fresh_tid(); const int lane = tid & 63, wave = __builtin_amdgcn_readfirstlane(tid >> 6), gw = blockIdx.x * NWAVES + wave; (void)wave; (void)gw; (void)lane
#define WSB (kargs()->ws)
#define x_ (kargs()->in[0])
#define ctx_ (kargs()->in[2])
#define out_ (kargs()->out)
#define hctx_ ((float*)(WSB + WS_HCTX))
#define MOD_ ((const float*)(WSB + WS_MOD))
#define UA_ ((bf16*)(WSB + WS_UO))
#define OB_ ((bf16*)(WSB + WS_OB))
#define F_ ((float*)(WSB + WS_UO))
#define PB_ ((bf16*)(WSB + WS_BIG))
#define OF_ ((float*)(WSB + WS_BIG))
#define ACT_ ((bf16*)(WSB + WS_BIG))
#define QB_ ((bf16*)(WSB + WS_QB))
#define KVB_ ((bf16*)(WSB + WS_KVB))
#define UB_ ((bf16*)(WSB + WS_UB))
#ifndef PROBE_G
#define PROBE_G 1
#endif
#ifndef PROBE_A
#define PROBE_A 1
#endif
#ifndef PROBE_S
#define PROBE_S 1
#endif
#define GSYNC() do { for (int s_ = 0; s_ < PROBE_S; ++s_) { xcd_barrier(bar); } } while (0)
    volatile LAS unsigned* MISC = (volatile LAS unsigned*)(ldsl + 131072 + 64);
    if (threadIdx.x < 2) MISC[threadIdx.x] = 0u;
    __syncthreads();
    grid.sync();
    XcdBarrier bar = xcd_barrier_post((unsigned*)(kargs()->ws + WS_BAR), MISC);

    for (int rep_ = 0; rep_ < PROBE_S; ++rep_) {
    { PHASE_IDS(); p0_mod(kargs(), ldsl, tid); }
    { PHASE_IDS(); p0_weights(kargs(), ldsl, gw, NGW, wave, lane); }
    }
    GSYNC();
    { PHASE_IDS(); pass_pre(x_, ctx_, kargs()->in[6], MOD_, 0, DM, UA_, MALL, gw, NGW, lane); }
    GSYNC();
    for (int L = 0; L < 2; ++L) {

        const int Mrows = L == 0 ? MALL : MLAT;
        { pg8::Gemm g{L == 0 ? UA_ : UB_, (const bf16*)(WSB + (L == 0 ? WS_WIN0 : WS_WIN1)), MALL, L == 0 ? N_IN0 : N_IN1, DM, DM};
          pg8::StaticOrder S; S.init(g.M, g.N, G, (int)blockIdx.x); pg8::EpiBf16 E{PB_, g.N};
          for (int rep_ = 0; rep_ < PROBE_G; ++rep_) pg8::gemm_phase<pg8::EpiBf16, pg8::StaticOrder, true, true>(ldsl, g, S, E); }
        GSYNC();
        if (L == 0) {
            { PHASE_IDS(); prep_ab(PB_, kargs()->in[15], kargs()->in[16], kargs()->in[17], kargs()->in[18], gw, NGW, lane); }
            GSYNC();
            for (int q = 0; q < 2; ++q) {
                pg8::Gemm g{PB_ + (q == 0 ? 1536 : 2048), (const bf16*)(WSB + (q == 0 ? WS_WUQ : WS_WUKV)), MALL, q == 0 ? N_UQ : N_UKV, 512, N_IN0};
                pg8::StaticOrder S; S.init(g.M, g.N, G, (int)blockIdx.x); pg8::EpiBf16 E{q == 0 ? QB_ : KVB_, g.N};
                for (int rep_ = 0; rep_ < PROBE_G; ++rep_) pg8::gemm_phase<pg8::EpiBf16, pg8::StaticOrder, true, true>(ldsl, g, S, E);
            }
            GSYNC();
            { PHASE_IDS(); prep_qb(QB_, gw, NGW, lane); }
            GSYNC();
            for (int rep_ = 0; rep_ < PROBE_A; ++rep_) attn_phase_ab(PB_, QB_, KVB_, OB_, (char*)lds);
        } else {
            { PHASE_IDS(); prep_cd(PB_, kargs()->in[23], kargs()->in[24], kargs()->in[26], kargs()->in[27], gw, NGW, lane); }
            GSYNC();
            for (int rep_ = 0; rep_ < PROBE_A; ++rep_) attn_phase_cd(PB_, OB_, kargs()->in[25], kargs()->in[28], (char*)lds);
        }
        GSYNC();
        { pg8::Gemm g{OB_, (const bf16*)(WSB + (L == 0 ? WS_WOUT0 : WS_WOUT1)), Mrows, DM, DM, DM};
          pg8::StaticOrder S; S.init(g.M, g.N, G, (int)blockIdx.x); pg8::EpiF32 E{OF_, DM};
          for (int rep_ = 0; rep_ < PROBE_G; ++rep_) pg8::gemm_phase<pg8::EpiF32, pg8::StaticOrder, true, true>(ldsl, g, S, E); }
        GSYNC();
        { PHASE_IDS(); pass_post(OF_, L == 0 ? x_ : out_, L == 0 ? ctx_ : hctx_, out_, hctx_, kargs()->in[7] + L * DM, MOD_ + (size_t)L * 3 * 12288, 2 * DM, kargs()->in[8] + L * DM, MOD_ + (size_t)L * 3 * 12288, 3 * DM, 4 * DM, UA_, Mrows, gw, NGW, lane); }
        GSYNC();
        { pg8::Gemm g{UA_, (const bf16*)(WSB + WS_WGU + (size_t)L * 44 * MiB), Mrows, N_GU, DM, DM};
          pg8::StaticOrder S; S.init(g.M, g.N, G, (int)blockIdx.x); pg8::EpiSwiglu E{ACT_, DFF};
          for (int rep_ = 0; rep_ < PROBE_G; ++rep_) pg8::gemm_phase<pg8::EpiSwiglu, pg8::StaticOrder, true, true>(ldsl, g, S, E); }
        GSYNC();
        { pg8::Gemm g{ACT_, (const bf16*)(WSB + WS_WD + (size_t)L * 22 * MiB), Mrows, DM, DFF, DFF};
          pg8::StaticOrder S; S.init(g.M, g.N, G, (int)blockIdx.x); pg8::EpiF32 E{F_, DM};
          for (int rep_ = 0; rep_ < PROBE_G; ++rep_) pg8::gemm_phase<pg8::EpiF32, pg8::StaticOrder, true, true>(ldsl, g, S, E); }
        GSYNC();
        { PHASE_IDS(); pass_post(F_, out_, hctx_, out_, hctx_, kargs()->in[9] + L * DM, MOD_ + (size_t)L * 3 * 12288, 5 * DM, kargs()->in[6] + DM, MOD_ + (size_t)3 * 12288, 0, DM, L == 0 ? UB_ : nullptr, Mrows, gw, NGW, lane); }
        if (L == 0) GSYNC();
    }
#undef GSYNC
}

constexpr int LDS_BYTES = 131072 + 1024;
extern "C" void kernel_launch(void* const* d_in, const int* in_sizes, int n_in, void* d_out, int out_size, void* d_ws, size_t ws_size, hipStream_t stream) {
    static int grid = 0;
    if (grid == 0) {
        if (n_in != 29 || out_size != MLAT * DM || ws_size < WS_END) { fprintf(stderr, "kernel_launch: unexpected shapes: n_in %d out %d ws %zu (need %zu)\n", n_in, out_size, ws_size, (size_t)WS_END); grid = -1; return; }
        int dev = 0, cus = 0, per_cu = 0;
        hipGetDevice(&dev); hipDeviceGetAttribute(&cus, hipDeviceAttributeMultiprocessorCount, dev);
        if (hipFuncSetAttribute((const void*)fwd_megakernel, hipFuncAttributeMaxDynamicSharedMemorySize, LDS_BYTES) != hipSuccess) { fprintf(stderr, "kernel_launch: hipFuncSetAttribute failed\n"); grid = -1; return; }
        if (hipOccupancyMaxActiveBlocksPerMultiprocessor(&per_cu, (const void*)fwd_megakernel, NTHR, LDS_BYTES) != hipSuccess || per_cu < 1) { fprintf(stderr, "kernel_launch: occupancy query says %d\n", per_cu); per_cu = 1; }
        (void)hipGetLastError();
        grid = cus;
        fprintf(stderr, "kernel_launch: grid %d (per_cu %d)\n", grid, per_cu);
    }
    if (grid < 0) return;
    if (hipMemsetAsync((char*)d_ws + WS_BAR, 0, BAR_BYTES, stream) != hipSuccess) { fprintf(stderr, "kernel_launch: hipMemsetAsync failed\n"); return; }
    KArgs a{};
    for (int i = 0; i < 29; ++i) a.in[i] = (const float*)d_in[i];
    a.out = (float*)d_out; a.ws = (unsigned char*)d_ws;
    void* params[] = {&a};
    const hipError_t e = hipLaunchCooperativeKernel((const void*)fwd_megakernel, dim3(grid), dim3(NTHR), params, LDS_BYTES, stream);
    if (e != hipSuccess) fprintf(stderr, "kernel_launch: cooperative launch failed: %s (grid %d)\n", hipGetErrorString(e), grid);
}
```

Before: 5.075 ms.

## Split latent/context GEMMs, bf16 GEMM outputs, split-K context rows, batched prep and post passes

```diff
diff --git a/kernel.hip b/kernel.hip
--- a/kernel.hip
+++ b/kernel.hip
@@ -3,7 +3,7 @@
 #include <cstdio>
 #include <cstdint>
 namespace cg = cooperative_groups;
-__device__ __forceinline__ int fresh_tid() { int t = threadIdx.x; asm volatile("" : "+v"(t)); return t; }
+__device__ __forceinline__ int fresh_tid(int wave0) { int l; asm volatile("v_mbcnt_lo_u32_b32 %0, -1, 0\n\tv_mbcnt_hi_u32_b32 %0, -1, %0" : "=v"(l)); return wave0 * 64 + l; }
 namespace pg8 {
 #define PG8_LAS __attribute__((address_space(3)))
 typedef unsigned short bf16_t;
@@ -17,7 +17,8 @@
 __host__ __device__ __forceinline__ int perm32(int rho) { const int n = rho >> 4, i = rho & 15; return 8 * (i >> 2) + 4 * n + (i & 3); }
 
 struct Unit { int pm, pn; };
-struct Gemm { const bf16_t* A; const bf16_t* Bt; int M, N, K, lda; };
+struct Gemm { const bf16_t* A; const bf16_t* Bt; int M, N, K, lda, ldb, nNr; };
+__host__ __device__ __forceinline__ Gemm mk_gemm(const bf16_t* A, const bf16_t* Bt, int M, int N, int K, int lda) { Gemm g; g.A = A; g.Bt = Bt; g.M = M; g.N = N; g.K = K; g.lda = lda; g.ldb = K; g.nNr = N / BM; return g; }
 
 struct StaticOrder {
     int nM, nN, nwg, G, c;
@@ -64,6 +65,22 @@
                     for (int n = 0; n < 2; ++n) *(f32x4*)(rowp + bj * HALF + n * 16) = acc[ai][bj][m][n]; }
     }
 };
+struct EpiF32Split {
+    static constexpr bool PERM = false, AFTER_DRAIN = false;
+    float* O; int ldc; int nNr; size_t sstride;
+    __device__ __forceinline__ void operator()(const f32x4 (&acc)[2][2][4][2], const Unit& u, int wr, int wc, int fr, int fq) const {
+        const int s = u.pn / nNr, pn = u.pn - s * nNr;
+        const int row0 = u.pm * BM + wr * 64 + fr, col0 = pn * BM + wc * 32 + 4 * fq; float* Ob = O + (size_t)s * sstride;
+#pragma unroll
+        for (int ai = 0; ai < 2; ++ai)
+#pragma unroll
+            for (int m = 0; m < 4; ++m) { float* rowp = Ob + (size_t)(row0 + ai * HALF + m * 16) * ldc + col0;
+#pragma unroll
+                for (int bj = 0; bj < 2; ++bj)
+#pragma unroll
+                    for (int n = 0; n < 2; ++n) *(f32x4*)(rowp + bj * HALF + n * 16) = acc[ai][bj][m][n]; }
+    }
+};
 __device__ __forceinline__ float silu_mul(float g, float u) { return g * __builtin_amdgcn_rcpf(1.0f + __builtin_amdgcn_exp2f(-1.4426950408889634f * g)) * u; }
 struct EpiSwiglu {
     static constexpr bool PERM = true, AFTER_DRAIN = false;
@@ -82,15 +99,17 @@
 };
 
 template <class Epi, class Sched, bool ALIGN_EPI = false, bool SP2 = false>
-__device__ __forceinline__ void gemm_phase(PG8_LAS unsigned char* lds, const Gemm g, const Sched& S, const Epi& E) {
-    const int tid = fresh_tid(), wid = __builtin_amdgcn_readfirstlane(tid >> 6), lane = tid & 63, wr = wid >> 2, wc = wid & 3, fr = lane & 15, fq = lane >> 4;
+__device__ __forceinline__ void gemm_phase(PG8_LAS unsigned char* lds, const Gemm g, const Sched& S, const Epi& E, const int wave0) {
+    const int tid = fresh_tid(wave0), wid = __builtin_amdgcn_readfirstlane(tid >> 6), lane = tid & 63, wr = wid >> 2, wc = wid & 3, fr = lane & 15, fq = lane >> 4;
     const int K = g.K, nt = K / BK;
     unsigned voffA[2], voffB[2];
 #pragma unroll
     for (int i = 0; i < 2; ++i) { int R, C; stage_rc(tid * 16 + i * 8192, R, C); const int Rb = Epi::PERM ? ((R & ~31) + perm32(R & 31)) : R;
-        voffA[i] = (unsigned)(R * g.lda + C) * 2u; voffB[i] = (unsigned)(Rb * K + C) * 2u; }
+        voffA[i] = (unsigned)(R * g.lda + C) * 2u; voffB[i] = (unsigned)(Rb * g.ldb + C) * 2u; }
     const size_t kstep = (size_t)(BK * 2);
-    const size_t hstepA = (size_t)HALF * g.lda * 2, hstepB = (size_t)HALF * K * 2;
+    const size_t hstepA = (size_t)HALF * g.lda * 2, hstepB = (size_t)HALF * g.ldb * 2; const size_t ksb = (size_t)K * 2;
+#define PG8_APTR(u) ((const char*)g.A + (size_t)(u).pm * tstepA + (size_t)((u).pn / g.nNr) * ksb)
+#define PG8_BPTR(u) ((const char*)g.Bt + (size_t)((u).pn % g.nNr) * tstepB + (size_t)((u).pn / g.nNr) * ksb)
     const size_t tstepA = 2 * hstepA, tstepB = 2 * hstepB;
     const unsigned ldsw = (unsigned)wid * 1024u;
     const int aoff = lds_byte(wr * 64 + fr, fq * 8), boff = lds_byte(wc * 32 + fr, fq * 8);
@@ -118,7 +137,7 @@
 #pragma unroll
                 for (int n = 0; n < 2; ++n) acc[a][b][m][n] = (f32x4){0.f, 0.f, 0.f, 0.f};
     bf16x8 At[4][2], B0[2][2], B1[2][2];
-    const char* cA = (const char*)g.A + (size_t)cur.pm * tstepA; const char* cB = (const char*)g.Bt + (size_t)cur.pn * tstepB;
+    const char* cA = PG8_APTR(cur); const char* cB = PG8_BPTR(cur);
     S.a_ready(cur);
     if constexpr (SP2) {
         PG8_STAGE(PG8_SB(0, 0), cB, voffB); PG8_STAGE(PG8_SB(0, 1), cB + hstepB, voffB); PG8_STAGE(PG8_SA(0, 0), cA, voffA); PG8_STAGE(PG8_SA(0, 1), cA + hstepA, voffA);
@@ -135,7 +154,7 @@
     }
     for (;;) {
         const bool has_next = S.next(ui + 1, nxt);
-        const char* nA = has_next ? (const char*)g.A + (size_t)nxt.pm * tstepA : cA; const char* nB = has_next ? (const char*)g.Bt + (size_t)nxt.pn * tstepB : cB;
+        const char* nA = has_next ? PG8_APTR(nxt) : cA; const char* nB = has_next ? PG8_BPTR(nxt) : cB;
         for (int t = 0; t < nt; t += 2) {
             const bool last = (t == nt - 2);
             const char* a1 = cA + (size_t)(t + 1) * kstep;
@@ -188,6 +207,8 @@
     if constexpr (!ALIGN_EPI) { if (wr == 0) PG8_BAR; }
     PG8_BAR;
     if constexpr (Epi::AFTER_DRAIN) { E.fused(acc, cur, wr, wc, fr, fq, lds, wid, lane); S.done(cur); }
+#undef PG8_APTR
+#undef PG8_BPTR
 #undef PG8_SA
 #undef PG8_SB
 #undef PG8_STAGE
@@ -323,9 +344,9 @@
 }
 
 template <int DQ, int MODE>
-__device__ __forceinline__ void attn_unit(const Args& a, char* lds) {
+__device__ __forceinline__ void attn_unit(const Args& a, char* lds, const int wave0) {
   constexpr int SHM_K = KVBLK * DQ * 2, NQ = DQ / 16, SDEPTH = (DQ == 192 || MODE == 2) ? 1 : 2;
-  const int tid = fresh_tid(), wid = tid >> 6, lane = tid & 63, r32 = lane & 31, hi = lane >> 5;
+  const int tid = fresh_tid(wave0), wid = tid >> 6, lane = tid & 63, r32 = lane & 31, hi = lane >> 5;
   char* V_lds = lds; char* K_lds = lds + 2 * SHM_V;
   float* ws = (float*)(lds + 2 * SHM_V + 2 * SHM_K) + wid * 64; float* li_l = ws; float* al_l = ws + 32;
   float* bias_l = (float*)(lds + 2 * SHM_V + 2 * SHM_K + 2048);
@@ -576,19 +597,38 @@
         store_u(U + (size_t)m * DM, lane, v, rstd, g, mv + sh_off, mv + sc_off);
     }
 }
-__device__ __forceinline__ void pass_post(const float* o, const float* hlat, const float* hctx, float* olat, float* octx, const float* gpost, const float* mod, int gt_off,
+__device__ __forceinline__ void pass_post(const bf16* o16, const float* opart, const float* hlat, const float* hctx, float* olat, float* octx, const float* gpost, const float* mod, int gt_off,
                                           const float* gpre, const float* modu, int sh_off, int sc_off, bf16* U, int nrows, int gw, int NGW, int lane) {
-    for (int m = gw; m < nrows; m += NGW) {
-        const float* hs = m < MLAT ? hlat + (size_t)m * DM : hctx + (size_t)(m - MLAT) * DM; float* hd = m < MLAT ? olat + (size_t)m * DM : octx + (size_t)(m - MLAT) * DM;
-        const float* mv = mod + (m < MLAT ? (m >> 13) : 2) * 12288; const float* orow = o + (size_t)m * DM;
-        f32x4 v[8]; float ss = 0.f;
-#pragma unroll
-        for (int j = 0; j < 8; ++j) { v[j] = *(const f32x4*)(orow + 256 * j + 4 * lane); ss += (v[j][0] * v[j][0] + v[j][1] * v[j][1]) + (v[j][2] * v[j][2] + v[j][3] * v[j][3]); }
-        const float rstd = rsqrtf(wave_sum(ss, lane) * (1.0f / DM) + EPS); float s2 = 0.f;
-#pragma unroll
-        for (int j = 0; j < 8; ++j) { const int ci = 256 * j + 4 * lane; const f32x4 g4 = *(const f32x4*)(gpost + ci), t4 = *(const f32x4*)(mv + gt_off + ci), h4 = *(const f32x4*)(hs + ci);
-            v[j] = h4 + t4 * (v[j] * rstd * g4); *(f32x4*)(hd + ci) = v[j]; s2 += (v[j][0] * v[j][0] + v[j][1] * v[j][1]) + (v[j][2] * v[j][2] + v[j][3] * v[j][3]); }
-        if (U) { const float* mu = modu + (m < MLAT ? (m >> 13) : 2) * 12288; const float rstd2 = rsqrtf(wave_sum(s2, lane) * (1.0f / DM) + EPS); store_u(U + (size_t)m * DM, lane, v, rstd2, gpre, mu + sh_off, mu + sc_off); }
+    for (int m0 = gw; m0 < nrows; m0 += 2 * NGW) {
+        int mr[2]; mr[0] = m0; mr[1] = m0 + NGW; const bool two = mr[1] < nrows; if (!two) mr[1] = m0;
+        f32x4 v[2][8], hh[2][8]; float ss[2];
+#pragma unroll
+        for (int r = 0; r < 2; ++r) { const int m = mr[r]; ss[r] = 0.f;
+            const float* hs = m < MLAT ? hlat + (size_t)m * DM : hctx + (size_t)(m - MLAT) * DM;
+            if (m < MLAT) { const bf16* orow = o16 + (size_t)m * DM;
+#pragma unroll
+                for (int j = 0; j < 8; ++j) { const v2u raw = *(const v2u*)(orow + 256 * j + 4 * lane);
+                    v[r][j] = (f32x4){__uint_as_float(raw.x << 16), __uint_as_float(raw.x & 0xffff0000u), __uint_as_float(raw.y << 16), __uint_as_float(raw.y & 0xffff0000u)}; }
+            } else { const float* orow = opart + (size_t)(m - MLAT) * DM;
+#pragma unroll
+                for (int j = 0; j < 8; ++j) { const int ci = 256 * j + 4 * lane;
+                    v[r][j] = (*(const f32x4*)(orow + ci) + *(const f32x4*)(orow + ci + (size_t)512 * DM)) + (*(const f32x4*)(orow + ci + (size_t)1024 * DM) + *(const f32x4*)(orow + ci + (size_t)1536 * DM)); } }
+#pragma unroll
+            for (int j = 0; j < 8; ++j) hh[r][j] = *(const f32x4*)(hs + 256 * j + 4 * lane);
+        }
+#pragma unroll
+        for (int r = 0; r < 2; ++r)
+#pragma unroll
+            for (int j = 0; j < 8; ++j) ss[r] += (v[r][j][0] * v[r][j][0] + v[r][j][1] * v[r][j][1]) + (v[r][j][2] * v[r][j][2] + v[r][j][3] * v[r][j][3]);
+#pragma unroll
+        for (int r = 0; r < 2; ++r) { const int m = mr[r]; if (r == 1 && !two) break;
+            float* hd = m < MLAT ? olat + (size_t)m * DM : octx + (size_t)(m - MLAT) * DM; const int vi = (m < MLAT ? (m >> 13) : 2); const float* mv = mod + vi * 12288;
+            const float rstd = rsqrtf(wave_sum(ss[r], lane) * (1.0f / DM) + EPS); float s2 = 0.f;
+#pragma unroll
+            for (int j = 0; j < 8; ++j) { const int ci = 256 * j + 4 * lane; const f32x4 g4 = *(const f32x4*)(gpost + ci), t4 = *(const f32x4*)(mv + gt_off + ci);
+                const f32x4 nv = hh[r][j] + t4 * (v[r][j] * rstd * g4); v[r][j] = nv; *(f32x4*)(hd + ci) = nv; s2 += (nv[0] * nv[0] + nv[1] * nv[1]) + (nv[2] * nv[2] + nv[3] * nv[3]); }
+            if (U) { const float* mu = modu + vi * 12288; const float rstd2 = rsqrtf(wave_sum(s2, lane) * (1.0f / DM) + EPS); store_u(U + (size_t)m * DM, lane, v[r], rstd2, gpre, mu + sh_off, mu + sc_off); }
+        }
     }
 }
 __device__ __forceinline__ void rope_cs(float pos, int j, float inv_nf, float& cs, float& sn) {
@@ -596,23 +636,24 @@
     float rev = pos * inv_freq * 0.15915494309189535f; rev -= rintf(rev);
     sn = __builtin_amdgcn_sinf(rev); cs = __builtin_amdgcn_cosf(rev);
 }
-__device__ __forceinline__ void head128(bf16* hp, const float* gain, bool rope, float prow, float pcol, int lane) {
-    const int j = lane & 31, s = lane >> 5, ia = 64 * s + j, ib = ia + 32;
-    float x = bf2f(hp[ia]), y = bf2f(hp[ib]);
-    const float rstd = rsqrtf(wave_sum(x * x + y * y, lane) * (1.0f / 128.0f) + EPS);
-    x = x * rstd * gain[ia]; y = y * rstd * gain[ib];
-    if (rope) { float cs, sn; rope_cs(s ? pcol : prow, j, 1.0f / 32.0f, cs, sn); const float nx = x * cs - y * sn, ny = y * cs + x * sn; x = nx; y = ny; }
-    hp[ia] = (bf16)f2bf(x); hp[ib] = (bf16)f2bf(y);
-}
-__device__ __forceinline__ void rope64(bf16* p, float prow, float pcol, int l32) {
-    const int j = l32 & 15, s = (l32 >> 4) & 1, ia = 32 * s + j, ib = ia + 16;
-    const float x = bf2f(p[ia]), y = bf2f(p[ib]); float cs, sn; rope_cs(s ? pcol : prow, j, 1.0f / 16.0f, cs, sn);
-    p[ia] = (bf16)f2bf(x * cs - y * sn); p[ib] = (bf16)f2bf(y * cs + x * sn);
-}
-__device__ __forceinline__ void norm512(bf16* p, const float* gain, int lane) {
-    const v4u raw = *(const v4u*)(p + 8 * lane); float x[8];
+template <int NH> __device__ __forceinline__ void heads_load(const bf16* base, int ia, float (&x)[NH], float (&y)[NH]) {
+#pragma unroll
+    for (int h = 0; h < NH; ++h) { x[h] = bf2f(base[h * 128 + ia]); y[h] = bf2f(base[h * 128 + ia + 32]); }
+}
+template <int NH> __device__ __forceinline__ void heads_finish(bf16* base, int ia, float (&x)[NH], float (&y)[NH], const float* gain, bool rope, float cs, float sn, int lane) {
+    const float ga = gain[ia], gb = gain[ia + 32];
+#pragma unroll
+    for (int h = 0; h < NH; ++h) {
+        const float rstd = rsqrtf(wave_sum(x[h] * x[h] + y[h] * y[h], lane) * (1.0f / 128.0f) + EPS);
+        float a = x[h] * rstd * ga, b = y[h] * rstd * gb;
+        if (rope) { const float na = a * cs - b * sn, nb = b * cs + a * sn; a = na; b = nb; }
+        base[h * 128 + ia] = (bf16)f2bf(a); base[h * 128 + ia + 32] = (bf16)f2bf(b); }
+}
+__device__ __forceinline__ void unpack8(const v4u raw, float (&x)[8]) {
 #pragma unroll
     for (int i = 0; i < 4; ++i) { x[2 * i] = __uint_as_float(raw[i] << 16); x[2 * i + 1] = __uint_as_float(raw[i] & 0xffff0000u); }
+}
+__device__ __forceinline__ void norm512_finish(bf16* p, const float (&x)[8], const float* gain, int lane) {
     float ss = 0.f;
 #pragma unroll
     for (int i = 0; i < 8; ++i) ss += x[i] * x[i];
@@ -621,13 +662,22 @@
     v4u w; w.x = pk2(x[0] * rstd * g0[0], x[1] * rstd * g0[1]); w.y = pk2(x[2] * rstd * g0[2], x[3] * rstd * g0[3]); w.z = pk2(x[4] * rstd * g1[0], x[5] * rstd * g1[1]); w.w = pk2(x[6] * rstd * g1[2], x[7] * rstd * g1[3]);
     *(v4u*)(p + 8 * lane) = w;
 }
+__device__ __forceinline__ void rope64(bf16* p, float prow, float pcol, int l32) {
+    const int j = l32 & 15, s = (l32 >> 4) & 1, ia = 32 * s + j, ib = ia + 16;
+    const float x = bf2f(p[ia]), y = bf2f(p[ib]); float cs, sn; rope_cs(s ? pcol : prow, j, 1.0f / 16.0f, cs, sn);
+    p[ia] = (bf16)f2bf(x * cs - y * sn); p[ib] = (bf16)f2bf(y * cs + x * sn);
+}
 __device__ __forceinline__ void prep_ab(bf16* P, const float* aqn, const float* akn, const float* bqn, const float* bkvn, int gw, int NGW, int lane) {
+    const int ia = 64 * (lane >> 5) + (lane & 31);
     for (int m = gw; m < MALL; m += NGW) {
         bf16* row = P + (size_t)m * N_IN0; const bool lat = m < MLAT; const int t = m & (SEQ - 1); const float pr = (float)(t >> 6), pc = (float)(t & 63);
-        for (int h = 0; h < 8; ++h) head128(row + h * 128, aqn, lat, pr, pc, lane);
-        for (int h = 0; h < 2; ++h) head128(row + 1024 + h * 128, akn, lat, pr, pc, lane);
-        norm512(row + 1536, bqn, lane); norm512(row + 2048, bkvn, lane);
+        float xq[8], yq[8], xk[2], yk[2], c1[8], c2[8];
+        heads_load<8>(row, ia, xq, yq); heads_load<2>(row + 1024, ia, xk, yk);
+        unpack8(*(const v4u*)(row + 1536 + 8 * lane), c1); unpack8(*(const v4u*)(row + 2048 + 8 * lane), c2);
         if (lat && lane < 32) rope64(row + 2560, pr, pc, lane);
+        float cs = 1.f, sn = 0.f; if (lat) rope_cs((lane >> 5) ? pc : pr, lane & 31, 1.0f / 32.0f, cs, sn);
+        heads_finish<8>(row, ia, xq, yq, aqn, lat, cs, sn, lane); heads_finish<2>(row + 1024, ia, xk, yk, akn, lat, cs, sn, lane);
+        norm512_finish(row + 1536, c1, bqn, lane); norm512_finish(row + 2048, c2, bkvn, lane);
     }
 }
 __device__ __forceinline__ void prep_qb(bf16* QB, int gw, int NGW, int lane) {
@@ -638,16 +688,22 @@
     }
 }
 __device__ __forceinline__ void prep_cd(bf16* P, const float* cqn, const float* ckn, const float* dqn, const float* dkn, int gw, int NGW, int lane) {
+    const int ia = 64 * (lane >> 5) + (lane & 31);
     for (int m = gw; m < MALL; m += NGW) {
         bf16* row = P + (size_t)m * N_IN1; const bool lat = m < MLAT; const int t = m & (SEQ - 1); const float pr = (float)(t >> 6), pc = (float)(t & 63);
-        if (lat) for (int h = 0; h < 8; ++h) head128(row + h * 128, cqn, true, pr, pc, lane);
-        for (int h = 0; h < 2; ++h) head128(row + 1024 + h * 128, ckn, lat, pr, pc, lane);
-        if (lat) for (int h = 0; h < 8; ++h) head128(row + 1536 + h * 128, dqn, false, 0.f, 0.f, lane);
-        for (int h = 0; h < 8; ++h) head128(row + 2560 + h * 128, dkn, false, 0.f, 0.f, lane);
+        float cs = 1.f, sn = 0.f; if (lat) rope_cs((lane >> 5) ? pc : pr, lane & 31, 1.0f / 32.0f, cs, sn);
+        float xk[2], yk[2], xd[8], yd[8];
+        heads_load<2>(row + 1024, ia, xk, yk); heads_load<8>(row + 2560, ia, xd, yd);
+        if (lat) {
+            float xq[8], yq[8], xe[8], ye[8];
+            heads_load<8>(row, ia, xq, yq); heads_load<8>(row + 1536, ia, xe, ye);
+            heads_finish<8>(row, ia, xq, yq, cqn, true, cs, sn, lane); heads_finish<8>(row + 1536, ia, xe, ye, dqn, false, 1.f, 0.f, lane);
+        }
+        heads_finish<2>(row + 1024, ia, xk, yk, ckn, lat, cs, sn, lane); heads_finish<8>(row + 2560, ia, xd, yd, dkn, false, 1.f, 0.f, lane);
     }
 }
 constexpr float LOG2E = 1.4426950408889634f;
-__device__ __forceinline__ void attn_phase_ab(const bf16* P0, const bf16* QB, const bf16* KVB, bf16* OB, char* lds) {
+__device__ __forceinline__ void attn_phase_ab(const bf16* P0, const bf16* QB, const bf16* KVB, bf16* OB, char* lds, const int wave0) {
     const int c = blockIdx.x, G = gridDim.x;
     for (int id = c; id < 1024 + 32; id += G) {
         att::Args a{};
@@ -660,7 +716,7 @@
             a.O = OB + (size_t)qrow0 * DM + h * 128; const float scale = 0.08838834764831845f; a.C = scale * LOG2E; a.thr_raw = 8.0f / scale;
 
 #ifndef DIS_A
-            att::attn_unit<128, 0>(a, lds);
+            att::attn_unit<128, 0>(a, lds, wave0);
 #endif
 
         } else {
@@ -668,13 +724,13 @@
             a.O = OB + (size_t)qrow0 * DM + 1024 + h * 128; const float scale = 0.07216878364870322f; a.C = scale * LOG2E; a.thr_raw = 8.0f / scale;
 
 #ifndef DIS_B
-            att::attn_unit<192, 0>(a, lds);
+            att::attn_unit<192, 0>(a, lds, wave0);
 #endif
 
         }
     }
 }
-__device__ __forceinline__ void attn_phase_cd(const bf16* P1, bf16* OB, const float* sink, const float* rpb, char* lds) {
+__device__ __forceinline__ void attn_phase_cd(const bf16* P1, bf16* OB, const float* sink, const float* rpb, char* lds, const int wave0) {
     const int c = blockIdx.x, G = gridDim.x;
     for (int id = c; id < 1024; id += G) {
         att::Args a{};
@@ -687,7 +743,7 @@
             a.Q = P1 + (size_t)qrow0 * N_IN1 + h * 128; a.K = P1 + 1024 + (h >> 2) * 128; a.V = P1 + 1280 + (h >> 2) * 128; a.O = OB + (size_t)qrow0 * DM + h * 128;
 
 #ifndef DIS_C
-            att::attn_unit<128, 1>(a, lds);
+            att::attn_unit<128, 1>(a, lds, wave0);
 #endif
 
         } else {
@@ -696,7 +752,7 @@
             a.Q = P1 + (size_t)qrow0 * N_IN1 + 1536 + h * 128; a.K = P1 + 2560 + h * 128; a.V = P1 + 3584 + h * 128; a.O = OB + (size_t)qrow0 * DM + 1024 + h * 128;
 
 #ifndef DIS_D
-            att::attn_unit<128, 2>(a, lds);
+            att::attn_unit<128, 2>(a, lds, wave0);
 #endif
 
         }
@@ -707,8 +763,9 @@
     extern __shared__ __attribute__((aligned(16))) unsigned char lds[];
     cg::grid_group grid = cg::this_grid();
     LAS unsigned char* ldsl = (LAS unsigned char*)lds;
+    const int wave0 = __builtin_amdgcn_readfirstlane(threadIdx.x >> 6);
     const int G = gridDim.x, NGW = G * NWAVES;
-#define PHASE_IDS() const int tid = fresh_tid(); const int lane = tid & 63, wave = __builtin_amdgcn_readfirstlane(tid >> 6), gw = blockIdx.x * NWAVES + wave; (void)wave; (void)gw; (void)lane
+#define PHASE_IDS() const int tid = fresh_tid(wave0); const int lane = tid & 63, wave = __builtin_amdgcn_readfirstlane(tid >> 6), gw = blockIdx.x * NWAVES + wave; (void)wave; (void)gw; (void)lane
 #define WSB (kargs()->ws)
 #define x_ (kargs()->in[0])
 #define ctx_ (kargs()->in[2])
@@ -717,7 +774,10 @@
 #define MOD_ ((const float*)(WSB + WS_MOD))
 #define UA_ ((bf16*)(WSB + WS_UO))
 #define OB_ ((bf16*)(WSB + WS_OB))
-#define F_ ((float*)(WSB + WS_UO))
+#define FB_ ((bf16*)(WSB + WS_UO))
+#define FP_ ((float*)(WSB + WS_UO + 64 * MiB))
+#define OFB_ ((bf16*)(WSB + WS_BIG))
+#define OFP_ ((float*)(WSB + WS_BIG + 128 * MiB))
 #define PB_ ((bf16*)(WSB + WS_BIG))
 #define OF_ ((float*)(WSB + WS_BIG))
 #define ACT_ ((bf16*)(WSB + WS_BIG))
@@ -750,43 +810,49 @@
     for (int L = 0; L < 2; ++L) {
 
         const int Mrows = L == 0 ? MALL : MLAT;
-        { pg8::Gemm g{L == 0 ? UA_ : UB_, (const bf16*)(WSB + (L == 0 ? WS_WIN0 : WS_WIN1)), MALL, L == 0 ? N_IN0 : N_IN1, DM, DM};
+        { pg8::Gemm g = pg8::mk_gemm(L == 0 ? UA_ : UB_, (const bf16*)(WSB + (L == 0 ? WS_WIN0 : WS_WIN1)), MALL, L == 0 ? N_IN0 : N_IN1, DM, DM);
           pg8::StaticOrder S; S.init(g.M, g.N, G, (int)blockIdx.x); pg8::EpiBf16 E{PB_, g.N};
-          for (int rep_ = 0; rep_ < PROBE_G; ++rep_) pg8::gemm_phase<pg8::EpiBf16, pg8::StaticOrder, true, true>(ldsl, g, S, E); }
+          for (int rep_ = 0; rep_ < PROBE_G; ++rep_) pg8::gemm_phase<pg8::EpiBf16, pg8::StaticOrder, true, true>(ldsl, g, S, E, wave0); }
         GSYNC();
         if (L == 0) {
             { PHASE_IDS(); prep_ab(PB_, kargs()->in[15], kargs()->in[16], kargs()->in[17], kargs()->in[18], gw, NGW, lane); }
             GSYNC();
             for (int q = 0; q < 2; ++q) {
-                pg8::Gemm g{PB_ + (q == 0 ? 1536 : 2048), (const bf16*)(WSB + (q == 0 ? WS_WUQ : WS_WUKV)), MALL, q == 0 ? N_UQ : N_UKV, 512, N_IN0};
+                pg8::Gemm g = pg8::mk_gemm(PB_ + (q == 0 ? 1536 : 2048), (const bf16*)(WSB + (q == 0 ? WS_WUQ : WS_WUKV)), MALL, q == 0 ? N_UQ : N_UKV, 512, N_IN0);
                 pg8::StaticOrder S; S.init(g.M, g.N, G, (int)blockIdx.x); pg8::EpiBf16 E{q == 0 ? QB_ : KVB_, g.N};
-                for (int rep_ = 0; rep_ < PROBE_G; ++rep_) pg8::gemm_phase<pg8::EpiBf16, pg8::StaticOrder, true, true>(ldsl, g, S, E);
+                for (int rep_ = 0; rep_ < PROBE_G; ++rep_) pg8::gemm_phase<pg8::EpiBf16, pg8::StaticOrder, true, true>(ldsl, g, S, E, wave0);
             }
             GSYNC();
             { PHASE_IDS(); prep_qb(QB_, gw, NGW, lane); }
             GSYNC();
-            for (int rep_ = 0; rep_ < PROBE_A; ++rep_) attn_phase_ab(PB_, QB_, KVB_, OB_, (char*)lds);
+            for (int rep_ = 0; rep_ < PROBE_A; ++rep_) attn_phase_ab(PB_, QB_, KVB_, OB_, (char*)lds, wave0);
         } else {
             { PHASE_IDS(); prep_cd(PB_, kargs()->in[23], kargs()->in[24], kargs()->in[26], kargs()->in[27], gw, NGW, lane); }
             GSYNC();
-            for (int rep_ = 0; rep_ < PROBE_A; ++rep_) attn_phase_cd(PB_, OB_, kargs()->in[25], kargs()->in[28], (char*)lds);
+            for (int rep_ = 0; rep_ < PROBE_A; ++rep_) attn_phase_cd(PB_, OB_, kargs()->in[25], kargs()->in[28], (char*)lds, wave0);
         }
         GSYNC();
-        { pg8::Gemm g{OB_, (const bf16*)(WSB + (L == 0 ? WS_WOUT0 : WS_WOUT1)), Mrows, DM, DM, DM};
-          pg8::StaticOrder S; S.init(g.M, g.N, G, (int)blockIdx.x); pg8::EpiF32 E{OF_, DM};
-          for (int rep_ = 0; rep_ < PROBE_G; ++rep_) pg8::gemm_phase<pg8::EpiF32, pg8::StaticOrder, true, true>(ldsl, g, S, E); }
+        { pg8::Gemm g = pg8::mk_gemm(OB_, (const bf16*)(WSB + (L == 0 ? WS_WOUT0 : WS_WOUT1)), MLAT, DM, DM, DM);
+          pg8::StaticOrder S; S.init(g.M, g.N, G, (int)blockIdx.x); pg8::EpiBf16 E{OFB_, DM};
+          for (int rep_ = 0; rep_ < PROBE_G; ++rep_) pg8::gemm_phase<pg8::EpiBf16, pg8::StaticOrder, true, true>(ldsl, g, S, E, wave0); }
+        if (L == 0) { pg8::Gemm g = pg8::mk_gemm(OB_ + (size_t)MLAT * DM, (const bf16*)(WSB + WS_WOUT0), 2 * NCTX, 4 * DM, DM / 4, DM); g.ldb = DM; g.nNr = DM / 256;
+          pg8::StaticOrder S; S.init(g.M, g.N, G, (int)blockIdx.x); pg8::EpiF32Split E{OFP_, DM, DM / 256, (size_t)2 * NCTX * DM};
+          for (int rep_ = 0; rep_ < PROBE_G; ++rep_) pg8::gemm_phase<pg8::EpiF32Split, pg8::StaticOrder, true, true>(ldsl, g, S, E, wave0); }
         GSYNC();
-        { PHASE_IDS(); pass_post(OF_, L == 0 ? x_ : out_, L == 0 ? ctx_ : hctx_, out_, hctx_, kargs()->in[7] + L * DM, MOD_ + (size_t)L * 3 * 12288, 2 * DM, kargs()->in[8] + L * DM, MOD_ + (size_t)L * 3 * 12288, 3 * DM, 4 * DM, UA_, Mrows, gw, NGW, lane); }
+        { PHASE_IDS(); pass_post(OFB_, OFP_, L == 0 ? x_ : out_, L == 0 ? ctx_ : hctx_, out_, hctx_, kargs()->in[7] + L * DM, MOD_ + (size_t)L * 3 * 12288, 2 * DM, kargs()->in[8] + L * DM, MOD_ + (size_t)L * 3 * 12288, 3 * DM, 4 * DM, UA_, Mrows, gw, NGW, lane); }
         GSYNC();
-        { pg8::Gemm g{UA_, (const bf16*)(WSB + WS_WGU + (size_t)L * 44 * MiB), Mrows, N_GU, DM, DM};
+        { pg8::Gemm g = pg8::mk_gemm(UA_, (const bf16*)(WSB + WS_WGU + (size_t)L * 44 * MiB), Mrows, N_GU, DM, DM);
           pg8::StaticOrder S; S.init(g.M, g.N, G, (int)blockIdx.x); pg8::EpiSwiglu E{ACT_, DFF};
-          for (int rep_ = 0; rep_ < PROBE_G; ++rep_) pg8::gemm_phase<pg8::EpiSwiglu, pg8::StaticOrder, true, true>(ldsl, g, S, E); }
+          for (int rep_ = 0; rep_ < PROBE_G; ++rep_) pg8::gemm_phase<pg8::EpiSwiglu, pg8::StaticOrder, true, true>(ldsl, g, S, E, wave0); }
         GSYNC();
-        { pg8::Gemm g{ACT_, (const bf16*)(WSB + WS_WD + (size_t)L * 22 * MiB), Mrows, DM, DFF, DFF};
-          pg8::StaticOrder S; S.init(g.M, g.N, G, (int)blockIdx.x); pg8::EpiF32 E{F_, DM};
-          for (int rep_ = 0; rep_ < PROBE_G; ++rep_) pg8::gemm_phase<pg8::EpiF32, pg8::StaticOrder, true, true>(ldsl, g, S, E); }
+        { pg8::Gemm g = pg8::mk_gemm(ACT_, (const bf16*)(WSB + WS_WD + (size_t)L * 22 * MiB), MLAT, DM, DFF, DFF);
+          pg8::StaticOrder S; S.init(g.M, g.N, G, (int)blockIdx.x); pg8::EpiBf16 E{FB_, DM};
+          for (int rep_ = 0; rep_ < PROBE_G; ++rep_) pg8::gemm_phase<pg8::EpiBf16, pg8::StaticOrder, true, true>(ldsl, g, S, E, wave0); }
+        if (L == 0) { pg8::Gemm g = pg8::mk_gemm(ACT_ + (size_t)MLAT * DFF, (const bf16*)(WSB + WS_WD), 2 * NCTX, 4 * DM, DFF / 4, DFF); g.ldb = DFF; g.nNr = DM / 256;
+          pg8::StaticOrder S; S.init(g.M, g.N, G, (int)blockIdx.x); pg8::EpiF32Split E{FP_, DM, DM / 256, (size_t)2 * NCTX * DM};
+          for (int rep_ = 0; rep_ < PROBE_G; ++rep_) pg8::gemm_phase<pg8::EpiF32Split, pg8::StaticOrder, true, true>(ldsl, g, S, E, wave0); }
         GSYNC();
-        { PHASE_IDS(); pass_post(F_, out_, hctx_, out_, hctx_, kargs()->in[9] + L * DM, MOD_ + (size_t)L * 3 * 12288, 5 * DM, kargs()->in[6] + DM, MOD_ + (size_t)3 * 12288, 0, DM, L == 0 ? UB_ : nullptr, Mrows, gw, NGW, lane); }
+        { PHASE_IDS(); pass_post(FB_, FP_, out_, hctx_, out_, hctx_, kargs()->in[9] + L * DM, MOD_ + (size_t)L * 3 * 12288, 5 * DM, kargs()->in[6] + DM, MOD_ + (size_t)3 * 12288, 0, DM, L == 0 ? UB_ : nullptr, Mrows, gw, NGW, lane); }
         if (L == 0) GSYNC();
     }
 #undef GSYNC
```

Measured after the change: 4.850 ms. 4.4% less time.
